# Optimization experiments

Measured on AMD Instinct MI355X. Metric: run time of the kernel, lower is better.

The kernel has to match this reference:

```python
"""Hybrid diffusion / flow-matching backbone: DEPTH layers over latent tokens with an un-noised context prefix.

Inputs:  x (BATCH, SEQ, D_MODEL) latent tokens on a row-major grid of width GRID_W,
         c (BATCH, D_MODEL) conditioning vector, ctx (BATCH, CTX_LEN, D_MODEL) context tokens,
         c_ctx (D_MODEL,) learned conditioning vector for context tokens, plus per-layer weights.
Output:  (BATCH, SEQ, D_MODEL) latent stream after DEPTH layers.

Each layer (same weights for context and latent tokens, adaLN modulation from SiLU(c) or SiLU(c_ctx)):
  1. macaron half-step SwiGLU FFN (residual weight 1/2, adaLN gate)
  2. parallel token mixers on one normalised input through ONE combined input projection:
       A: grouped-query attention, QK-RMSNorm, 2-D axial rotary (latent only), 128-query block sweep
       B: differential attention (two softmax maps, learned lambda, per-head RMSNorm, (1-lambda_init))
       C: Fourier mixing: real part of 2-D DFT over (positions, group channels) per channel group
     each branch -> D_MODEL, merged by per-channel sigmoid gates (one per branch), one output projection
  3. macaron half-step SwiGLU FFN
Latent queries attend in one softmax to all latent keys plus all context keys; context queries attend
only to context keys; the Fourier mixer treats context and latent as separate sequences.
"""
import math
import jax, jax.numpy as jnp
from jax import lax

D_MODEL = 1024
BATCH = 2
SEQ = 8192
DEPTH = 2

GRID_W = 64
CTX_LEN = 256
HEAD_DIM = 64
A_HEADS = 8
A_KV_HEADS = 2
A_GROUP = A_HEADS // A_KV_HEADS
B_HEADS = 4
B_V_DIM = 2 * HEAD_DIM
C_GROUPS = 4
C_GROUP_DIM = 128
N_BRANCH = 3
BRANCH_W = 512
A_Q_W = A_HEADS * HEAD_DIM
A_KV_W = A_KV_HEADS * HEAD_DIM
B_QK_W = B_HEADS * 2 * HEAD_DIM
B_V_W = B_HEADS * B_V_DIM
C_W = C_GROUPS * C_GROUP_DIM
GATE_W = N_BRANCH * D_MODEL
IN_W = A_Q_W + 2 * A_KV_W + 2 * B_QK_W + B_V_W + C_W + GATE_W
D_FF = ((8 * D_MODEL // 3 + 127) // 128) * 128
N_MOD = 9
Q_BLOCK = 128
ROPE_THETA = 10000.0
EPS = 1e-6


def rmsnorm(x, g):
    xf = x.astype(jnp.float32)
    y = xf * lax.rsqrt(jnp.mean(xf * xf, axis=-1, keepdims=True) + EPS)
    return (y * g.astype(jnp.float32)).astype(x.dtype)


def modulate(x, shift, scale):
    return x * (1 + scale[:, None, :]) + shift[:, None, :]


def swiglu(x, wi, wo):
    g, u = jnp.split(x @ wi, 2, axis=-1)
    return (jax.nn.silu(g) * u) @ wo


def ffn_half(h, m, k, g_norm, wi, wo):
    hn = modulate(rmsnorm(h, g_norm), m[3 * k], m[3 * k + 1])
    return h + 0.5 * m[3 * k + 2][:, None, :] * swiglu(hn, wi, wo)


def axial_rope(n_tok):
    rows = n_tok // GRID_W
    row = jnp.repeat(jnp.arange(rows, dtype=jnp.float32), GRID_W)
    col = jnp.tile(jnp.arange(GRID_W, dtype=jnp.float32), rows)
    n_freq = HEAD_DIM // 4
    inv = jnp.power(ROPE_THETA, -jnp.arange(n_freq, dtype=jnp.float32) / n_freq)
    ang = jnp.concatenate([row[:, None] * inv, col[:, None] * inv], axis=-1)
    return jnp.cos(ang), jnp.sin(ang)


def apply_rope(x, cos, sin):
    shp = (1, x.shape[1]) + (1,) * (x.ndim - 3) + (x.shape[-1] // 2,)
    cs = cos.reshape(shp).astype(x.dtype)
    sn = sin.reshape(shp).astype(x.dtype)
    x1, x2 = jnp.split(x, 2, axis=-1)
    return jnp.concatenate([x1 * cs - x2 * sn, x1 * sn + x2 * cs], axis=-1)


def split_projection(z):
    sizes = (A_Q_W, A_KV_W, A_KV_W, B_QK_W, B_QK_W, B_V_W, C_W)
    idx = []
    o = 0
    for s in sizes:
        o += s
        idx.append(o)
    return jnp.split(z, idx, axis=-1)


def project_tokens(hn, w_in, qk_g, cos, sin):
    bn, n = hn.shape[:2]
    qa, ka, va, qb, kb, vb, uc, gl = split_projection(hn @ w_in)
    qa = rmsnorm(qa.reshape(bn, n, A_KV_HEADS, A_GROUP, HEAD_DIM), qk_g[0])
    ka = rmsnorm(ka.reshape(bn, n, A_KV_HEADS, HEAD_DIM), qk_g[1])
    va = va.reshape(bn, n, A_KV_HEADS, HEAD_DIM)
    qb = rmsnorm(qb.reshape(bn, n, B_HEADS, 2, HEAD_DIM), qk_g[2])
    kb = rmsnorm(kb.reshape(bn, n, B_HEADS, 2, HEAD_DIM), qk_g[3])
    vb = vb.reshape(bn, n, B_HEADS, B_V_DIM)
    if cos is not None:
        qa = apply_rope(qa, cos, sin)
        ka = apply_rope(ka, cos, sin)
        qb = apply_rope(qb, cos, sin)
        kb = apply_rope(kb, cos, sin)
    uc = uc.reshape(bn, n, C_GROUPS, C_GROUP_DIM)
    return qa, ka, va, qb, kb, vb, uc, gl


def gqa_attend(q, k, v):
    s = jnp.einsum('bqhgd,bkhd->bhgqk', q.astype(jnp.float32) * HEAD_DIM ** -0.5, k.astype(jnp.float32))
    p = jax.nn.softmax(s, axis=-1)
    return jnp.einsum('bhgqk,bkhd->bqhgd', p.astype(v.dtype), v)


def diff_attend(q, k, v, lam):
    s = jnp.einsum('bqhmd,bkhmd->bhmqk', q.astype(jnp.float32) * HEAD_DIM ** -0.5, k.astype(jnp.float32))
    p = jax.nn.softmax(s, axis=-1)
    p = p[:, :, 0] - lam * p[:, :, 1]
    return jnp.einsum('bhqk,bkhe->bqhe', p.astype(v.dtype), v)


def sweep_query_blocks(fn, q):
    bn, s = q.shape[:2]
    nb = s // Q_BLOCK
    blocks = jnp.moveaxis(q.reshape((bn, nb, Q_BLOCK) + q.shape[2:]), 1, 0)
    out = jnp.moveaxis(lax.map(fn, blocks), 0, 1)
    return out.reshape((bn, s) + out.shape[3:])


def diff_lambda(lp, lam_init):
    lpf = lp.astype(jnp.float32)
    return jnp.exp(jnp.sum(lpf[0] * lpf[1])) - jnp.exp(jnp.sum(lpf[2] * lpf[3])) + lam_init


def fourier_mix(u):
    f = jnp.fft.fft2(u.astype(jnp.float32), axes=(1, 3), norm='ortho')
    return jnp.real(f).astype(u.dtype)


def merge_branches(ya, yb, yc, gl, w_branch, w_out):
    bn, n = ya.shape[:2]
    br = jnp.stack([ya.reshape(bn, n, BRANCH_W), yb.reshape(bn, n, BRANCH_W), yc.reshape(bn, n, BRANCH_W)], axis=2)
    proj = jnp.einsum('bnie,ied->bnid', br, w_branch)
    gates = jax.nn.sigmoid(gl.reshape(bn, n, N_BRANCH, D_MODEL))
    return jnp.sum(gates * proj, axis=2) @ w_out


def setup_inputs(seed: int = 0) -> dict:
    key = jax.random.key(seed)
    ks = jax.random.split(key, 16)
    f32 = jnp.float32
    d = D_MODEL
    x = jax.random.normal(ks[0], (BATCH, SEQ, d), f32)
    c = jax.random.normal(ks[1], (BATCH, d), f32)
    ctx = jax.random.normal(ks[2], (BATCH, CTX_LEN, d), f32)
    c_ctx = jax.random.normal(ks[3], (d,), f32)
    w_ada = jax.random.normal(ks[4], (DEPTH, d, N_MOD * d), f32) * (0.5 * d ** -0.5)
    b_ada = jax.random.normal(ks[5], (DEPTH, N_MOD * d), f32) * 0.02
    norm_g = 1.0 + 0.05 * jax.random.normal(ks[6], (DEPTH, 3, d), f32)
    ffn_wi = jax.random.normal(ks[7], (DEPTH, 2, d, 2 * D_FF), f32) * d ** -0.5
    ffn_wo = jax.random.normal(ks[8], (DEPTH, 2, D_FF, d), f32) * D_FF ** -0.5
    w_in = jax.random.normal(ks[9], (DEPTH, d, IN_W), f32) * d ** -0.5
    qk_g = 1.0 + 0.05 * jax.random.normal(ks[10], (DEPTH, 4, HEAD_DIM), f32)
    diff_lam = 0.1 * jax.random.normal(ks[11], (DEPTH, 4, HEAD_DIM), f32)
    diff_subln_g = 1.0 + 0.05 * jax.random.normal(ks[12], (DEPTH, B_V_DIM), f32)
    w_branch = jax.random.normal(ks[13], (DEPTH, N_BRANCH, BRANCH_W, d), f32) * BRANCH_W ** -0.5
    w_out = jax.random.normal(ks[14], (DEPTH, d, d), f32) * d ** -0.5
    return {"x": x, "c": c, "ctx": ctx, "c_ctx": c_ctx, "w_ada": w_ada, "b_ada": b_ada,
            "norm_g": norm_g, "ffn_wi": ffn_wi, "ffn_wo": ffn_wo, "w_in": w_in, "qk_g": qk_g,
            "diff_lam": diff_lam, "diff_subln_g": diff_subln_g, "w_branch": w_branch, "w_out": w_out}


def reference(x, c, ctx, c_ctx, w_ada, b_ada, norm_g, ffn_wi, ffn_wo, w_in, qk_g,
              diff_lam, diff_subln_g, w_branch, w_out):
    cos, sin = axial_rope(x.shape[1])
    h, hc = x, ctx
    for l in range(DEPTH):
        last = l == DEPTH - 1
        ml = jnp.split(jax.nn.silu(c) @ w_ada[l] + b_ada[l], N_MOD, axis=-1)
        mc = jnp.split(jax.nn.silu(c_ctx)[None] @ w_ada[l] + b_ada[l], N_MOD, axis=-1)

        h = ffn_half(h, ml, 0, norm_g[l, 0], ffn_wi[l, 0], ffn_wo[l, 0])
        hc = ffn_half(hc, mc, 0, norm_g[l, 0], ffn_wi[l, 0], ffn_wo[l, 0])

        hn = modulate(rmsnorm(h, norm_g[l, 1]), ml[3], ml[4])
        hcn = modulate(rmsnorm(hc, norm_g[l, 1]), mc[3], mc[4])
        qa, ka, va, qb, kb, vb, uc, gl = project_tokens(hn, w_in[l], qk_g[l], cos, sin)
        qa_c, ka_c, va_c, qb_c, kb_c, vb_c, uc_c, gl_c = project_tokens(hcn, w_in[l], qk_g[l], None, None)
        lam_init = 0.8 - 0.6 * math.exp(-0.3 * l)
        lam = diff_lambda(diff_lam[l], lam_init)

        ka_all = jnp.concatenate([ka_c, ka], axis=1)
        va_all = jnp.concatenate([va_c, va], axis=1)
        kb_all = jnp.concatenate([kb_c, kb], axis=1)
        vb_all = jnp.concatenate([vb_c, vb], axis=1)
        ya = sweep_query_blocks(lambda qblk: gqa_attend(qblk, ka_all, va_all), qa)
        yb = sweep_query_blocks(lambda qblk: diff_attend(qblk, kb_all, vb_all, lam), qb)
        yb = rmsnorm(yb, diff_subln_g[l]) * (1.0 - lam_init)
        yc = fourier_mix(uc)
        h = h + ml[5][:, None, :] * merge_branches(ya, yb, yc, gl, w_branch[l], w_out[l])

        if not last:
            ya_c = gqa_attend(qa_c, ka_c, va_c)
            yb_c = rmsnorm(diff_attend(qb_c, kb_c, vb_c, lam), diff_subln_g[l]) * (1.0 - lam_init)
            yc_c = fourier_mix(uc_c)
            hc = hc + mc[5][:, None, :] * merge_branches(ya_c, yb_c, yc_c, gl_c, w_branch[l], w_out[l])

        h = ffn_half(h, ml, 2, norm_g[l, 2], ffn_wi[l, 1], ffn_wo[l, 1])
        if not last:
            hc = ffn_half(hc, mc, 2, norm_g[l, 2], ffn_wi[l, 1], ffn_wo[l, 1])
    return h
```

## Files before the change

kernel.hip:

```cpp
#include <hip/hip_runtime.h>
#include <hip/hip_cooperative_groups.h>
#include <hip/hip_bf16.h>
#include <cstdio>
#include <cstdint>
#include <cmath>
namespace cg = cooperative_groups;

namespace pg8 {
#define PG8_LAS __attribute__((address_space(3)))
typedef unsigned short bf16_t;
typedef short bf16x8 __attribute__((ext_vector_type(8)));
typedef float f32x4 __attribute__((ext_vector_type(4)));
typedef unsigned u32x4 __attribute__((ext_vector_type(4)));
constexpr int BM = 256, BK = 64, HALF = 128, HTB = HALF * BK * 2  , STAGE_BYTES = 8 * HTB, NXCD = 8, WGM = 8;

__host__ __device__ __forceinline__ int lds_byte(int r, int c) { const int st = (r >> 4) * 2 + (c >> 5), rr = r & 15, cc = c & 31, ob = rr * 64 + cc * 2; return st * 1024 + (ob ^ (((ob >> 9) & 1) << 5)); }
__host__ __device__ __forceinline__ void stage_rc(int b, int& R, int& C) { const int st = b / 1024, sb = b % 1024, swz = sb ^ (((sb >> 9) & 1) << 5); R = (st >> 1) * 16 + swz / 64; C = (st & 1) * 32 + (swz % 64) / 2; }
__host__ __device__ __forceinline__ int perm32(int rho) { const int n = rho >> 4, i = rho & 15; return 8 * (i >> 2) + 4 * n + (i & 3); }

struct Unit { int pm, pn; };
struct Gemm { const bf16_t* A; const bf16_t* Bt; int M, N, K, lda, ldb; };

struct StaticOrder {
    int nM, nN, nwg, G, c;
    __host__ __device__ void init(int M, int N, int G_, int c_) { nM = M / BM; nN = N / BM; nwg = nM * nN; G = G_; c = c_; }
    __host__ __device__ bool next(int i, Unit& u) const {
        const long L = (long)i * G + c; if (L >= nwg) return false;
        int wgid = (int)L; { const int q = nwg / NXCD, r = nwg % NXCD, xcd = wgid % NXCD, off = wgid / NXCD; wgid = (xcd < r ? xcd * (q + 1) : r * (q + 1) + (xcd - r) * q) + off; }
        const int nig = WGM * nN, gid = wgid / nig, fm = gid * WGM, gsz = (nM - fm) < WGM ? (nM - fm) : WGM;
        u.pm = fm + ((wgid % nig) % gsz); u.pn = (wgid % nig) / gsz; return true;
    }
    __device__ __forceinline__ void a_ready(const Unit&) const {}
    __device__ __forceinline__ void done(const Unit&) const {}
    __device__ __forceinline__ size_t aoff(const Unit&) const { return 0; }
    __device__ __forceinline__ size_t boff(const Unit&) const { return 0; }
};


__device__ __forceinline__ unsigned cvt_pk_bf16(float lo, float hi) { unsigned r; asm volatile("v_cvt_pk_bf16_f32 %0, %1, %2" : "=v"(r) : "v"(lo), "v"(hi)); return r; }
typedef float f32x2 __attribute__((ext_vector_type(2)));

template <class Epi, class Sched, bool ALIGN_EPI = false, bool SP2 = false>
__device__ __forceinline__ void gemm_phase(PG8_LAS unsigned char* lds, const Gemm g, const Sched& S, const Epi& E) {
    int tid_ = threadIdx.x; asm volatile("" : "+v"(tid_)); const int tid = tid_, wid = __builtin_amdgcn_readfirstlane(tid >> 6), lane = tid & 63, wr = wid >> 2, wc = wid & 3, fr = lane & 15, fq = lane >> 4;
    const int K = g.K, nt = K / BK;
    unsigned voffA[2], voffB[2];
#pragma unroll
    for (int i = 0; i < 2; ++i) { int R, C; stage_rc(tid * 16 + i * 8192, R, C); const int Rb = Epi::PERM ? ((R & ~31) + perm32(R & 31)) : R;
        voffA[i] = (unsigned)(R * g.lda + C) * 2u; voffB[i] = (unsigned)(Rb * g.ldb + C) * 2u; }
    const size_t kstep = (size_t)(BK * 2);
    const size_t hstepA = (size_t)HALF * g.lda * 2, hstepB = (size_t)HALF * g.ldb * 2;
    const size_t tstepA = 2 * hstepA, tstepB = 2 * hstepB;
    const unsigned ldsw = (unsigned)wid * 1024u;
    const int aoff = lds_byte(wr * 64 + fr, fq * 8), boff = lds_byte(wc * 32 + fr, fq * 8);
#define PG8_SA(b, h) (((b) * 2 + (h)) * HTB)
#define PG8_SB(b, h) ((4 + (b) * 2 + (h)) * HTB)
#define PG8_STAGE(bufoff, gbase, voff) do { _Pragma("unroll") for (int _i = 0; _i < 2; ++_i) \
        __builtin_amdgcn_global_load_lds((const unsigned*)((const char*)(gbase) + (voff)[_i]), (PG8_LAS unsigned*)(lds + (bufoff) + ldsw + _i * 8192), 16, 0, 0); } while (0)
#define PG8_LDA(dst, b, h) do { _Pragma("unroll") for (int m = 0; m < 4; ++m) _Pragma("unroll") for (int k = 0; k < 2; ++k) dst[m][k] = *(const PG8_LAS bf16x8*)(lds + PG8_SA(b, h) + aoff + m * 2048 + k * 1024); } while (0)
#define PG8_LDB(dst, b, h) do { _Pragma("unroll") for (int n = 0; n < 2; ++n) _Pragma("unroll") for (int k = 0; k < 2; ++k) dst[n][k] = *(const PG8_LAS bf16x8*)(lds + PG8_SB(b, h) + boff + n * 2048 + k * 1024); } while (0)
#define PG8_MMA(ai, bj, At, Bt) do { __builtin_amdgcn_s_setprio(1); _Pragma("unroll") for (int m = 0; m < 4; ++m) _Pragma("unroll") for (int n = 0; n < 2; ++n) _Pragma("unroll") for (int k = 0; k < 2; ++k) \
        acc[ai][bj][m][n] = __builtin_amdgcn_mfma_f32_16x16x32_bf16(Bt[n][k], At[m][k], acc[ai][bj][m][n], 0, 0, 0); __builtin_amdgcn_s_setprio(0); } while (0)
#define PG8_WAIT_V(n) asm volatile("s_waitcnt vmcnt(" #n ")" ::: "memory")
#define PG8_WAIT_L(n) asm volatile("s_waitcnt lgkmcnt(" #n ")" ::: "memory")
#define PG8_BAR __builtin_amdgcn_s_barrier()
#define PG8_SCHED __builtin_amdgcn_sched_barrier(0)
    Unit cur, nxt; int ui = 0;
    if (!S.next(0, cur)) return;
    f32x4 acc[2][2][4][2];
#pragma unroll
    for (int a = 0; a < 2; ++a)
#pragma unroll
        for (int b = 0; b < 2; ++b)
#pragma unroll
            for (int m = 0; m < 4; ++m)
#pragma unroll
                for (int n = 0; n < 2; ++n) acc[a][b][m][n] = (f32x4){0.f, 0.f, 0.f, 0.f};
    bf16x8 At[4][2], B0[2][2], B1[2][2];
    const char* cA = (const char*)g.A + (size_t)cur.pm * tstepA + S.aoff(cur); const char* cB = (const char*)g.Bt + (size_t)cur.pn * tstepB + S.boff(cur);
    S.a_ready(cur);
    if constexpr (SP2) {
        PG8_STAGE(PG8_SB(0, 0), cB, voffB); PG8_STAGE(PG8_SB(0, 1), cB + hstepB, voffB); PG8_STAGE(PG8_SA(0, 0), cA, voffA); PG8_STAGE(PG8_SA(0, 1), cA + hstepA, voffA);
        if (wr == 1) PG8_BAR;
        PG8_WAIT_V(2); PG8_BAR;
        PG8_STAGE(PG8_SB(1, 0), cB + kstep, voffB); PG8_STAGE(PG8_SA(1, 0), cA + kstep, voffA); PG8_STAGE(PG8_SB(1, 1), cB + hstepB + kstep, voffB);
        PG8_WAIT_V(6); PG8_BAR;
    } else {
        PG8_STAGE(PG8_SB(0, 0), cB, voffB); PG8_STAGE(PG8_SA(0, 0), cA, voffA); PG8_STAGE(PG8_SB(0, 1), cB + hstepB, voffB); PG8_STAGE(PG8_SA(0, 1), cA + hstepA, voffA);
        if (wr == 1) PG8_BAR;
        PG8_WAIT_V(4); PG8_BAR;
        PG8_STAGE(PG8_SB(1, 0), cB + kstep, voffB); PG8_STAGE(PG8_SA(1, 0), cA + kstep, voffA); PG8_STAGE(PG8_SB(1, 1), cB + hstepB + kstep, voffB);
        PG8_WAIT_V(6); PG8_BAR;
    }
    for (;;) {
        const bool has_next = S.next(ui + 1, nxt);
        const char* nA = has_next ? (const char*)g.A + (size_t)nxt.pm * tstepA + S.aoff(nxt) : cA; const char* nB = has_next ? (const char*)g.Bt + (size_t)nxt.pn * tstepB + S.boff(nxt) : cB;
        for (int t = 0; t < nt; t += 2) {
            const bool last = (t == nt - 2);
            const char* a1 = cA + (size_t)(t + 1) * kstep;
            const char* a2 = last ? nA : cA + (size_t)(t + 2) * kstep; const char* b2 = last ? nB : cB + (size_t)(t + 2) * kstep;
            const char* a3 = a2 + kstep; const char* b3 = b2 + kstep;
            if (last && has_next) S.a_ready(nxt);
            if constexpr (SP2) {
            PG8_LDB(B0, 0, 0); PG8_LDB(B1, 0, 1); PG8_SCHED; PG8_LDA(At, 0, 0); PG8_STAGE(PG8_SA(1, 1), a1 + hstepA, voffA);
            PG8_WAIT_V(8); PG8_WAIT_L(0); PG8_BAR; PG8_MMA(0, 0, At, B0); PG8_MMA(0, 1, At, B1); PG8_BAR; PG8_SCHED;
            PG8_LDA(At, 0, 1); PG8_STAGE(PG8_SB(0, 0), b2, voffB); PG8_STAGE(PG8_SB(0, 1), b2 + hstepB, voffB); PG8_STAGE(PG8_SA(0, 0), a2, voffA);
            PG8_WAIT_V(8); PG8_WAIT_L(0); PG8_BAR; PG8_MMA(1, 0, At, B0); PG8_MMA(1, 1, At, B1); PG8_BAR; PG8_SCHED;
            PG8_LDB(B0, 1, 0); PG8_LDB(B1, 1, 1); PG8_SCHED; PG8_LDA(At, 1, 0); PG8_STAGE(PG8_SA(0, 1), a2 + hstepA, voffA);
            PG8_WAIT_V(8); PG8_WAIT_L(0); PG8_BAR; PG8_MMA(0, 0, At, B0); PG8_MMA(0, 1, At, B1); PG8_BAR; PG8_SCHED;
            PG8_LDA(At, 1, 1); PG8_STAGE(PG8_SB(1, 0), b3, voffB); PG8_STAGE(PG8_SB(1, 1), b3 + hstepB, voffB); PG8_STAGE(PG8_SA(1, 0), a3, voffA);
            PG8_WAIT_V(8); PG8_WAIT_L(0); PG8_BAR; PG8_MMA(1, 0, At, B0); PG8_MMA(1, 1, At, B1); PG8_BAR; PG8_SCHED;
            } else {
            PG8_LDB(B0, 0, 0); PG8_SCHED; PG8_LDA(At, 0, 0); PG8_STAGE(PG8_SA(1, 1), a1 + hstepA, voffA);
            PG8_WAIT_L(8); PG8_BAR; PG8_WAIT_L(0); PG8_MMA(0, 0, At, B0); PG8_BAR; PG8_SCHED;
            PG8_LDB(B1, 0, 1); PG8_STAGE(PG8_SB(0, 0), b2, voffB);
            PG8_BAR; PG8_WAIT_L(0); PG8_MMA(0, 1, At, B1); PG8_BAR;
            PG8_LDA(At, 0, 1); PG8_STAGE(PG8_SA(0, 0), a2, voffA);
            PG8_BAR; PG8_WAIT_L(0); PG8_MMA(1, 0, At, B0); PG8_BAR; PG8_SCHED;
            PG8_STAGE(PG8_SB(0, 1), b2 + hstepB, voffB);
            PG8_WAIT_V(6); PG8_BAR; PG8_MMA(1, 1, At, B1); PG8_BAR;
            PG8_LDB(B0, 1, 0); PG8_SCHED; PG8_LDA(At, 1, 0); PG8_STAGE(PG8_SA(0, 1), a2 + hstepA, voffA);
            PG8_WAIT_L(8); PG8_BAR; PG8_WAIT_L(0); PG8_MMA(0, 0, At, B0); PG8_BAR; PG8_SCHED;
            PG8_LDB(B1, 1, 1); PG8_STAGE(PG8_SB(1, 0), b3, voffB);
            PG8_BAR; PG8_WAIT_L(0); PG8_MMA(0, 1, At, B1); PG8_BAR;
            PG8_LDA(At, 1, 1); PG8_STAGE(PG8_SA(1, 0), a3, voffA);
            PG8_BAR; PG8_WAIT_L(0); PG8_MMA(1, 0, At, B0); PG8_BAR; PG8_SCHED;
            PG8_STAGE(PG8_SB(1, 1), b3 + hstepB, voffB);
            PG8_WAIT_V(6); PG8_BAR; PG8_MMA(1, 1, At, B1); PG8_BAR;
            }
        }
        if constexpr (ALIGN_EPI) { if (wr == 0) PG8_BAR; }
        if constexpr (!Epi::AFTER_DRAIN) { E(acc, cur, wr, wc, fr, fq); S.done(cur); }
        if (!has_next) break;
#pragma unroll
        for (int a = 0; a < 2; ++a)
#pragma unroll
            for (int b = 0; b < 2; ++b)
#pragma unroll
                for (int m = 0; m < 4; ++m)
#pragma unroll
                    for (int n = 0; n < 2; ++n) acc[a][b][m][n] = (f32x4){0.f, 0.f, 0.f, 0.f};
        cur = nxt; cA = nA; cB = nB; ++ui;
        if constexpr (ALIGN_EPI) { if (wr == 1) PG8_BAR; }
    }
    PG8_WAIT_V(0);
    if constexpr (!ALIGN_EPI) { if (wr == 0) PG8_BAR; }
    PG8_BAR;
    if constexpr (Epi::AFTER_DRAIN) { E.fused(acc, cur, wr, wc, fr, fq, lds, wid, lane); S.done(cur); }
#undef PG8_SA
#undef PG8_SB
#undef PG8_STAGE
#undef PG8_LDA
#undef PG8_LDB
#undef PG8_MMA
#undef PG8_WAIT_V
#undef PG8_WAIT_L
#undef PG8_BAR
#undef PG8_SCHED
}
}


namespace attn_body {
using bf16=__hip_bfloat16;
using bf16x8=__attribute__((ext_vector_type(8)))short;
using s16x4=__attribute__((ext_vector_type(4)))short;
using f32x16=__attribute__((ext_vector_type(16)))float;
using u32x4=__attribute__((ext_vector_type(4)))unsigned;
constexpr int D=64;
constexpr int NW=8,QBLK=32,QB=QBLK*NW,KVBLK=64;
constexpr int ATTN_UNIT_ROWS=QB;
__device__ __forceinline__ int crow(int r,int hi){return (r&3)+8*(r>>2)+4*hi;}
#define SBAR() __builtin_amdgcn_sched_barrier(0)
constexpr int NSLOT=3, SLOTB=8192;
constexpr int LDS_K=0, LDS_V=NSLOT*SLOTB, LDS_WS=2*NSLOT*SLOTB, LDS_OST=LDS_WS+NW*64*4, LDS_BYTES=LDS_OST+NW*4096;
constexpr float C2=0.125f*1.4426950408889634f;
__device__ __forceinline__ void glds16(const void*gsrc,unsigned lds_dst){unsigned keep;
  asm volatile("s_mov_b32 %0, m0\n\ts_mov_b32 m0, %2\n\ts_nop 0\n\tglobal_load_lds_dwordx4 %1, off\n\ts_mov_b32 m0, %0":"=&s"(keep):"v"(gsrc),"s"(lds_dst):"memory");}
__device__ __forceinline__ float max3f(float a,float b,float c){float r;asm("v_max3_f32 %0, %1, %2, %3":"=v"(r):"v"(a),"v"(b),"v"(c));return r;}
__device__ __forceinline__ float max2f(float a,float b){float r;asm("v_max_f32_e32 %0, %1, %2":"=v"(r):"v"(a),"v"(b));return r;}
__device__ __forceinline__ float fadd_s(float a,float b){float r;asm("v_add_f32_e32 %0, %1, %2":"=v"(r):"v"(a),"v"(b));return r;}
__device__ __forceinline__ float fsub_s(float a,float b){float r;asm("v_sub_f32_e32 %0, %1, %2":"=v"(r):"v"(a),"v"(b));return r;}
typedef float f32x2_t __attribute__((ext_vector_type(2))); typedef __bf16 bf16x2_t __attribute__((ext_vector_type(2)));
__device__ __forceinline__ unsigned cvtpk_s(float lo,float hi){f32x2_t v={lo,hi};bf16x2_t b=__builtin_convertvector(v,bf16x2_t);return __builtin_bit_cast(unsigned,b);}
#define WAIT_BAR(N) asm volatile("s_waitcnt vmcnt(" #N ") lgkmcnt(0)\n\ts_barrier":::"memory")

__device__ __forceinline__ void qkt(f32x16&p0,f32x16&p1,const char*Kslot,const bf16x8*qr,const f32x16&negm,int r32,int hi){
  const char*kb=Kslot+hi*1024+r32*16;
  #pragma unroll
  for(int d0=0;d0<4;++d0){
    const bf16x8 b0=*reinterpret_cast<const bf16x8*>(kb+d0*2048);
    const bf16x8 b1=*reinterpret_cast<const bf16x8*>(kb+d0*2048+512);
    if(d0==0){p0=__builtin_amdgcn_mfma_f32_32x32x16_bf16(b0,qr[0],negm,0,0,0);p1=__builtin_amdgcn_mfma_f32_32x32x16_bf16(b1,qr[0],negm,0,0,0);}
    else{p0=__builtin_amdgcn_mfma_f32_32x32x16_bf16(b0,qr[d0],p0,0,0,0);p1=__builtin_amdgcn_mfma_f32_32x32x16_bf16(b1,qr[d0],p1,0,0,0);}}
}
typedef __attribute__((address_space(3))) const char* lds_cptr;
typedef short v4i16_t __attribute__((ext_vector_type(4)));
__device__ __forceinline__ void kload8(bf16x8*kf,lds_cptr kp){
  kf[0]=*(const __attribute__((address_space(3))) bf16x8*)(kp);      kf[1]=*(const __attribute__((address_space(3))) bf16x8*)(kp+512);
  kf[2]=*(const __attribute__((address_space(3))) bf16x8*)(kp+2048); kf[3]=*(const __attribute__((address_space(3))) bf16x8*)(kp+2560);
  kf[4]=*(const __attribute__((address_space(3))) bf16x8*)(kp+4096); kf[5]=*(const __attribute__((address_space(3))) bf16x8*)(kp+4608);
  kf[6]=*(const __attribute__((address_space(3))) bf16x8*)(kp+6144); kf[7]=*(const __attribute__((address_space(3))) bf16x8*)(kp+6656);
}
__device__ __forceinline__ void kload2(bf16x8*kf,lds_cptr kp,int j){ kf[2*j]=*(const __attribute__((address_space(3))) bf16x8*)(kp+j*2048); kf[2*j+1]=*(const __attribute__((address_space(3))) bf16x8*)(kp+j*2048+512); }
__device__ __forceinline__ s16x4 vtr(lds_cptr p){ return __builtin_bit_cast(s16x4,__builtin_amdgcn_ds_read_tr16_b64_v4i16((__attribute__((address_space(3))) v4i16_t*)p)); }
__device__ __forceinline__ float rowmax(const f32x16&p0,const f32x16&p1){
  float a=max3f(p0[0],p0[1],p1[0]),b=max3f(p0[2],p0[3],p1[1]);a=max3f(a,p1[2],p1[3]);
  #pragma unroll
  for(int r=4;r<16;r+=4){a=max3f(a,p0[r],p0[r+1]);b=max3f(b,p0[r+2],p0[r+3]);a=max3f(a,p1[r],p1[r+1]);b=max3f(b,p1[r+2],p1[r+3]);}
  const float m=max2f(a,b);
  auto rr=__builtin_amdgcn_permlane32_swap(__float_as_uint(m),__float_as_uint(m),false,false);
  return max2f(__uint_as_float(rr[0]),__uint_as_float(rr[1]));
}
__device__ __forceinline__ void pv(f32x16*o,int vb,bf16x8 pa0,bf16x8 pa1,bf16x8 pa2,bf16x8 pa3){
  #pragma unroll
  for(int d0=0;d0<2;++d0){s16x4 lo[4],hi[4];
    #pragma unroll
    for(int ks=0;ks<4;++ks){
      asm volatile("ds_read_b64_tr_b16 %0,%1 offset:%c2":"=&v"(lo[ks]):"v"(vb),"i"(d0*4096+ks*1024):"memory");
      asm volatile("ds_read_b64_tr_b16 %0,%1 offset:%c2":"=&v"(hi[ks]):"v"(vb),"i"(d0*4096+ks*1024+512):"memory");}
    asm volatile("s_waitcnt lgkmcnt(0)":::"memory");SBAR();
    #define PK(k) (bf16x8){lo[k][0],lo[k][1],lo[k][2],lo[k][3],hi[k][0],hi[k][1],hi[k][2],hi[k][3]}
    o[d0]=__builtin_amdgcn_mfma_f32_32x32x16_bf16(pa0,PK(0),o[d0],0,0,0);
    o[d0]=__builtin_amdgcn_mfma_f32_32x32x16_bf16(pa1,PK(1),o[d0],0,0,0);
    o[d0]=__builtin_amdgcn_mfma_f32_32x32x16_bf16(pa2,PK(2),o[d0],0,0,0);
    o[d0]=__builtin_amdgcn_mfma_f32_32x32x16_bf16(pa3,PK(3),o[d0],0,0,0);
    #undef PK
  }
}

#ifndef ATTN_STORE16
#define ATTN_STORE16(p,v) (*(u32x4*)(p)=(v))
#endif
template<int THRL> __device__ __forceinline__ void attn_unit(const bf16*Q0,int ldq,const bf16*__restrict__ Kh,int ldk,const bf16*__restrict__ Vh,int ldv,bf16*O0,int ldo,int NT,char*shm){
  int tid_=threadIdx.x; asm volatile("":"+v"(tid_)); const int tid=tid_,lane=tid&63,r32=lane&31,hi=lane>>5; const int wid=__builtin_amdgcn_readfirstlane(tid>>6);
  const bf16*Qw=Q0+(long)(wid*QBLK)*ldq;
  const unsigned lds0=(unsigned)(uintptr_t)shm;
  float*wsf=(float*)(shm+LDS_WS)+wid*64;
  const bf16*ksrc=Kh+(long)lane*ldk+wid*8;
  const bf16*vsrc=Vh+(long)(16*(wid&3)+(lane>>2))*ldv+(wid>>2)*32+(lane&3)*8;
  const unsigned kdst=lds0+LDS_K+wid*1024, vdst=lds0+LDS_V+wid*1024;
  #define DMA_K(t,slot) glds16(ksrc+(long)(t)*KVBLK*ldk,(unsigned)__builtin_amdgcn_readfirstlane(kdst+(slot)))
  #define DMA_V(t,slot) glds16(vsrc+(long)(t)*KVBLK*ldv,(unsigned)__builtin_amdgcn_readfirstlane(vdst+(slot)))
  const int vb0=(int)(lds0+LDS_V)+((lane>>4)&1)*32+(lane&3)*8+(4*hi+((lane&15)>>2))*64;
  const char*Kbase=shm+LDS_K; bf16x8 kf[8];
  const lds_cptr shm3=(lds_cptr)shm; const lds_cptr kp0=shm3+LDS_K+hi*1024+r32*16; const lds_cptr vp0=shm3+LDS_V+((lane>>4)&1)*32+(lane&3)*8+(4*hi+((lane&15)>>2))*64;
  DMA_K(0,0);DMA_V(0,0);DMA_K(1,SLOTB);
  bf16x8 qr[4];
  #pragma unroll
  for(int d0=0;d0<4;++d0)qr[d0]=*reinterpret_cast<const bf16x8*>(&Qw[(long)r32*ldq+d0*16+hi*8]);
  float mhat=0.f,l_reg=0.f;f32x16 o[2];o[0]=f32x16{};o[1]=f32x16{};f32x16 negm=f32x16{};asm volatile("":"+v"(negm));
  #define CMASK(P0,P1,t) do{}while(0)
  bool resc=false;
  #define START(P0,P1) do{ const float rm=rowmax(P0,P1); resc=false; \
    { const float dl=rm; mhat=fadd_s(mhat,dl); \
      _Pragma("unroll") for(int r=0;r<16;++r){P0[r]=fsub_s(P0[r],dl);P1[r]=fsub_s(P1[r],dl);} \
      _Pragma("unroll") for(int r=0;r<16;++r)negm[r]=-mhat; asm volatile("":"+v"(negm)); } \
    _Pragma("unroll") for(int r=0;r<16;++r)P0[r]=__builtin_amdgcn_exp2f(P0[r]); }while(0)
  #define RESC() do{ if(resc){ asm volatile("s_waitcnt lgkmcnt(0)":::"memory"); \
      _Pragma("unroll") for(int d_=0;d_<2;++d_) _Pragma("unroll") for(int r=0;r<16;++r)o[d_][r]*=wsf[crow(r,hi)]; } }while(0)
  f32x16 pA0,pA1,pB0,pB1;
  int sl_prev=0,sl_cur=0,sl_next=SLOTB;
  #define ROT() do{sl_prev=sl_cur;sl_cur=sl_next;sl_next=(sl_next==(NSLOT-1)*SLOTB)?0:sl_next+SLOTB;}while(0)
  DMA_K(2,2*SLOTB);
  WAIT_BAR(3);
  qkt(pA0,pA1,Kbase,qr,negm,r32,hi);asm volatile("s_nop 15\n\ts_nop 7":"+v"(pA0),"+v"(pA1));CMASK(pA0,pA1,0);
  START(pA0,pA1);
  _Pragma("unroll") for(int r=0;r<16;++r)pA1[r]=__builtin_amdgcn_exp2f(pA1[r]);
  WAIT_BAR(0);
  DMA_K(3,0);DMA_V(1,SLOTB);
  ROT();
  kload8(kf,kp0+sl_cur);
  WAIT_BAR(2);
  s16x4 vlo[8],vhi[8]; u32x4 pw0,pw1,pw2,pw3;
  #define PKW(P,B) cvtpk_s(P[B],P[B+1])
  #define PAF(k) __builtin_bit_cast(bf16x8,pw##k)
  #define VFR(i) (bf16x8){vlo[i][0],vlo[i][1],vlo[i][2],vlo[i][3],vhi[i][0],vhi[i][1],vhi[i][2],vhi[i][3]}
  #define PIN(x) asm volatile("":"+v"(x))
  #define MX3(a,b,c) __builtin_fmaxf(__builtin_fmaxf((a),(b)),(c))
  #define GAPA(MF,A0,A1,A2,A3,W0,W1,PW) do{ MF; sacc+=A0; sacc+=A1; sacc+=A2; sacc+=A3; PIN(sacc); W0; W1; PIN(PW); SBAR(); }while(0)
  #define EX(v) __builtin_amdgcn_exp2f(v)
  #define GAPB(MF,X,B) do{ MF; X[B]=EX(X[B]); X[B+1]=EX(X[B+1]); X[B+2]=EX(X[B+2]); X[B+3]=EX(X[B+3]); PIN(X); SBAR(); }while(0)
  #define VRD(i) do{ vlo[i]=vtr(vp_+(((i)>>2)*4096+((i)&3)*1024)); vhi[i]=vtr(vp_+(((i)>>2)*4096+((i)&3)*1024+512)); }while(0)
  #define KRD(G,j) do{ if(G){ kload2(kf,kp0+sl_next,j); SBAR(); } }while(0)
  #define STEP(C0,C1,P0,P1,t,GK,GV,GL) do{ SBAR(); \
    const lds_cptr vp_=vp0+sl_prev; \
    VRD(0); SBAR(); float sacc=(P0[0]+P0[1]); \
    GAPA(C0=__builtin_amdgcn_mfma_f32_32x32x16_bf16(kf[0],qr[0],negm,0,0,0), P0[2],P0[3],P0[4],P0[5],     pw0[0]=PKW(P0,0), pw0[1]=PKW(P0,2), pw0); \
    VRD(4); SBAR(); GAPA(C1=__builtin_amdgcn_mfma_f32_32x32x16_bf16(kf[1],qr[0],negm,0,0,0), P0[6],P0[7],P0[8],P0[9],     pw0[2]=PKW(P0,4), pw0[3]=PKW(P0,6), pw0); \
    VRD(1); SBAR(); GAPA(C0=__builtin_amdgcn_mfma_f32_32x32x16_bf16(kf[2],qr[1],C0,0,0,0),   P0[10],P0[11],P0[12],P0[13], pw1[0]=PKW(P0,8), pw1[1]=PKW(P0,10), pw1); \
    VRD(5); SBAR(); GAPA(C1=__builtin_amdgcn_mfma_f32_32x32x16_bf16(kf[3],qr[1],C1,0,0,0),   P0[14],P0[15],P1[0],P1[1],   pw1[2]=PKW(P0,12),pw1[3]=PKW(P0,14), pw1); \
    VRD(2); SBAR(); GAPA(C0=__builtin_amdgcn_mfma_f32_32x32x16_bf16(kf[4],qr[2],C0,0,0,0),   P1[2],P1[3],P1[4],P1[5],     pw2[0]=PKW(P1,0), pw2[1]=PKW(P1,2), pw2); \
    VRD(6); SBAR(); GAPA(C1=__builtin_amdgcn_mfma_f32_32x32x16_bf16(kf[5],qr[2],C1,0,0,0),   P1[6],P1[7],P1[8],P1[9],     pw2[2]=PKW(P1,4), pw2[3]=PKW(P1,6), pw2); \
    VRD(3); SBAR(); GAPA(C0=__builtin_amdgcn_mfma_f32_32x32x16_bf16(kf[6],qr[3],C0,0,0,0),   P1[10],P1[11],P1[12],P1[13], pw3[0]=PKW(P1,8), pw3[1]=PKW(P1,10), pw3); \
    VRD(7); SBAR(); GAPA(C1=__builtin_amdgcn_mfma_f32_32x32x16_bf16(kf[7],qr[3],C1,0,0,0),   P1[14],P1[15],0.f,0.f,       pw3[2]=PKW(P1,12),pw3[3]=PKW(P1,14), pw3); \
    l_reg+=sacc; \
    if(GK){DMA_K((t)+3,sl_cur);} if(GV){DMA_V((t)+1,sl_next);} \
    CMASK(C0,C1,t); \
    { float a=MX3(C0[0],C0[1],C1[0]),b=MX3(C0[2],C0[3],C1[1]); a=MX3(a,C1[2],C1[3]); \
      _Pragma("unroll") for(int r=4;r<16;r+=4){a=MX3(a,C0[r],C0[r+1]);b=MX3(b,C0[r+2],C0[r+3]);a=MX3(a,C1[r],C1[r+1]);b=MX3(b,C1[r+2],C1[r+3]);} \
      float rm=__builtin_fmaxf(a,b); { auto rr=__builtin_amdgcn_permlane32_swap(__float_as_uint(rm),__float_as_uint(rm),false,false); rm=__builtin_fmaxf(__uint_as_float(rr[0]),__uint_as_float(rr[1])); } \
      resc=false; \
      if(__builtin_expect(__any(rm>(float)THRL),0)){ const float dl=__builtin_fmaxf(rm,0.f); mhat+=dl; \
        _Pragma("unroll") for(int r=0;r<16;++r){C0[r]-=dl;C1[r]-=dl;} \
        _Pragma("unroll") for(int r=0;r<16;++r)negm[r]=-mhat; asm volatile("":"+v"(negm)); \
        const float f=__builtin_amdgcn_exp2f(-dl); l_reg*=f; if(hi==0)wsf[r32]=f; resc=true; } } \
    SBAR(); \
    GAPB(o[0]=__builtin_amdgcn_mfma_f32_32x32x16_bf16(PAF(0),VFR(0),o[0],0,0,0), C0,0); \
    GAPB(o[1]=__builtin_amdgcn_mfma_f32_32x32x16_bf16(PAF(0),VFR(4),o[1],0,0,0), C0,4); \
    KRD(GL,0); GAPB(o[0]=__builtin_amdgcn_mfma_f32_32x32x16_bf16(PAF(1),VFR(1),o[0],0,0,0), C0,8); \
    KRD(GL,1); GAPB(o[1]=__builtin_amdgcn_mfma_f32_32x32x16_bf16(PAF(1),VFR(5),o[1],0,0,0), C0,12); \
    KRD(GL,2); GAPB(o[0]=__builtin_amdgcn_mfma_f32_32x32x16_bf16(PAF(2),VFR(2),o[0],0,0,0), C1,0); \
    KRD(GL,3); GAPB(o[1]=__builtin_amdgcn_mfma_f32_32x32x16_bf16(PAF(2),VFR(6),o[1],0,0,0), C1,4); \
    GAPB(o[0]=__builtin_amdgcn_mfma_f32_32x32x16_bf16(PAF(3),VFR(3),o[0],0,0,0), C1,8); \
    GAPB(o[1]=__builtin_amdgcn_mfma_f32_32x32x16_bf16(PAF(3),VFR(7),o[1],0,0,0), C1,12); \
    }while(0)
  int t=1;
  #undef CMASK
  #define CMASK(P0,P1,t) do{}while(0)
  for(;t+5<NT;t+=2){
    STEP(pB0,pB1,pA0,pA1,t,true,true,true);     WAIT_BAR(2); RESC(); ROT();
    STEP(pA0,pA1,pB0,pB1,t+1,true,true,true);   WAIT_BAR(2); RESC(); ROT();
  }
  #undef CMASK
  #define CMASK(P0,P1,t) do{}while(0)
  #define ENDW(tt) do{ if((tt)+3<NT){WAIT_BAR(2);} else if((tt)+2<NT){WAIT_BAR(1);} else {WAIT_BAR(0);} }while(0)
  for(;t+1<NT;t+=2){
    STEP(pB0,pB1,pA0,pA1,t,(t+3<NT),(t+1<NT),(t+1<NT));       ENDW(t);   RESC(); ROT();
    STEP(pA0,pA1,pB0,pB1,t+1,(t+4<NT),(t+2<NT),(t+2<NT));     ENDW(t+1); RESC(); ROT();
  }
  STEP(pB0,pB1,pA0,pA1,NT-1,false,false,false); RESC();
  { float sacc=pB0[0]+pB0[1]; _Pragma("unroll") for(int r=2;r<16;++r)sacc+=pB0[r]; _Pragma("unroll") for(int r=0;r<16;++r)sacc+=pB1[r]; l_reg+=sacc;
    pw0=(u32x4){PKW(pB0,0),PKW(pB0,2),PKW(pB0,4),PKW(pB0,6)};pw1=(u32x4){PKW(pB0,8),PKW(pB0,10),PKW(pB0,12),PKW(pB0,14)};pw2=(u32x4){PKW(pB1,0),PKW(pB1,2),PKW(pB1,4),PKW(pB1,6)};pw3=(u32x4){PKW(pB1,8),PKW(pB1,10),PKW(pB1,12),PKW(pB1,14)};
    SBAR(); pv(o,vb0+sl_cur,PAF(0),PAF(1),PAF(2),PAF(3)); }
  #undef PKW
  #undef PAF
  #undef VFR
  #undef PIN
  #undef MX3
  #undef GAPA
  #undef GAPB
  #undef EX
  #undef VRD
  #undef KRD
  #undef STEP
  #undef ENDW
  {auto rr=__builtin_amdgcn_permlane32_swap(__float_as_uint(l_reg),__float_as_uint(l_reg),false,false);l_reg=__uint_as_float(rr[0])+__uint_as_float(rr[1]);}
  if(hi==0)wsf[32+r32]=l_reg;asm volatile("s_waitcnt lgkmcnt(0)":::"memory");
  float rli[16];
  #pragma unroll
  for(int r=0;r<16;++r)rli[r]=__builtin_amdgcn_rcpf(wsf[32+crow(r,hi)]);
  bf16*Ow=O0+(long)(wid*QBLK)*ldo;
  { bf16*stg=(bf16*)(shm+LDS_OST)+wid*2048;
    #pragma unroll
    for(int r=0;r<16;++r){const int orow=crow(r,hi);
      #pragma unroll
      for(int d0=0;d0<2;++d0)stg[orow*64+d0*32+r32]=__float2bfloat16(o[d0][r]*rli[r]);}
    asm volatile("s_waitcnt lgkmcnt(0)":::"memory");
    #pragma unroll
    for(int i=0;i<4;++i){const int row=i*8+(lane>>3),ch=lane&7; const u32x4 v=*(const u32x4*)(stg+row*64+ch*8); ATTN_STORE16(Ow+(long)row*ldo+ch*8,v);} }
  asm volatile("s_waitcnt lgkmcnt(0)\n\ts_barrier":::"memory");
  #undef DMA_K
  #undef DMA_V
  #undef CMASK
  #undef START
  #undef RESC
  #undef ROT
}
constexpr int ATTN_LDS_BYTES=LDS_BYTES;
#undef SBAR
#undef WAIT_BAR
}


constexpr int NWAVES = 8;
constexpr int DMODEL = 1024, NBATCH = 2, SEQL = 8192, CTXL = 256, RPB = SEQL + CTXL, MROWS = NBATCH * RPB, NLAYER = 2;
constexpr int DFF = 2816, NUP = 2 * DFF, INW = 5888, ZW = 5376, NMODV = 9, MODW = NMODV * DMODEL;
constexpr int ZQA = 0, ZKA = 512, ZVA = 640, ZQB = 768, ZKB = 1280, ZVB = 1792, ZGATE = 2304;
constexpr int TPB = RPB / 256;
constexpr float EPSN = 1e-6f;
constexpr int HN = 4096;

constexpr size_t MiB = 1u << 20, KiB = 1024;
constexpr size_t WS_CTL = 0, CTL_ZERO_BYTES = 64 * KiB;
constexpr size_t WS_MOD = 1 * MiB;
constexpr size_t WS_CAS256 = 1 * MiB + 512 * KiB;
constexpr size_t WS_HC = 2 * MiB;
constexpr size_t WS_WUP0 = 4 * MiB, WS_WDN0 = 15 * MiB, WS_WUP1 = 20 * MiB + 512 * KiB, WS_WDN1 = 31 * MiB + 512 * KiB;
constexpr size_t WS_WIN = 37 * MiB, WS_WC = 47 * MiB + 512 * KiB, WS_WBR = 48 * MiB + 512 * KiB, WS_WOUT = 51 * MiB + 512 * KiB;
constexpr size_t WS_HN = 54 * MiB;
constexpr size_t WS_Z = 87 * MiB;
constexpr size_t WS_T1T = 261 * MiB;
constexpr size_t WS_T2 = 278 * MiB;
constexpr size_t WS_PQ = 295 * MiB;
constexpr size_t WS_CAS = 311 * MiB;
constexpr size_t WS_END = 343 * MiB;
static_assert(WS_Z + (size_t)MROWS * ZW * 2 <= WS_T1T && WS_HN + (size_t)MROWS * DMODEL * 2 <= WS_Z && WS_WOUT + 2 * MiB <= WS_HN, "ws map");
constexpr int CW_BAR = 4096;
constexpr int CW_Q = 1024;

constexpr int LDS_BYTES = 147456, MISC_OFF = 131072 + 320;

#define GAS __attribute__((address_space(1)))
#define LAS __attribute__((address_space(3)))
typedef unsigned short bf16;
typedef unsigned v4u __attribute__((ext_vector_type(4)));
typedef float f32x4 __attribute__((ext_vector_type(4)));
#define LDS_WAIT() asm volatile("s_waitcnt lgkmcnt(0)" ::: "memory")

__device__ __forceinline__ float bf2f(unsigned v) { return __uint_as_float(v << 16); }
__device__ __forceinline__ float bflo(unsigned w) { return __uint_as_float(w << 16); }
__device__ __forceinline__ float bfhi(unsigned w) { return __uint_as_float(w & 0xffff0000u); }
__device__ __forceinline__ unsigned pk2(float lo, float hi) { return pg8::cvt_pk_bf16(lo, hi); }
__device__ __forceinline__ float fexp(float x) { return __builtin_amdgcn_exp2f(x * 1.4426950408889634f); }
__device__ __forceinline__ float sigm(float x) { return __builtin_amdgcn_rcpf(1.0f + fexp(-x)); }
__device__ __forceinline__ float siluf(float x) { return x * sigm(x); }
__device__ __forceinline__ float wave_sum(float v) {
#pragma unroll
    for (int o = 1; o < 64; o <<= 1) v += __shfl_xor(v, o);
    return v;
}

namespace pg8 {
struct EpiStore {
    static constexpr bool PERM = true, AFTER_DRAIN = false;
    bf16_t* O; int ldc; int sig_from; int rbase, rmul;
    __device__ __forceinline__ void operator()(const f32x4 (&acc)[2][2][4][2], const Unit& u, int wr, int wc, int fr, int fq) const {
        const int row0 = u.pm * BM + wr * 64 + fr, col0 = u.pn * BM + wc * 32 + 8 * fq;
        const bool sg = (u.pn * BM) >= sig_from;
#pragma unroll
        for (int ai = 0; ai < 2; ++ai)
#pragma unroll
            for (int m = 0; m < 4; ++m) { const int row = row0 + ai * HALF + m * 16; bf16_t* rowp = O + (size_t)(rbase + row * rmul) * ldc + col0;
#pragma unroll
                for (int bj = 0; bj < 2; ++bj) { f32x4 v0 = acc[ai][bj][m][0], v1 = acc[ai][bj][m][1];
                    if (sg) { v0[0] = sigm(v0[0]); v0[1] = sigm(v0[1]); v0[2] = sigm(v0[2]); v0[3] = sigm(v0[3]); v1[0] = sigm(v1[0]); v1[1] = sigm(v1[1]); v1[2] = sigm(v1[2]); v1[3] = sigm(v1[3]); }
                    u32x4 w; w.x = cvt_pk_bf16(v0[0], v0[1]); w.y = cvt_pk_bf16(v0[2], v0[3]); w.z = cvt_pk_bf16(v1[0], v1[1]); w.w = cvt_pk_bf16(v1[2], v1[3]);
                    *(u32x4*)(rowp + bj * HALF) = w; } }
    }
};
struct EpiSwiGLU {
    static constexpr bool PERM = true, AFTER_DRAIN = false;
    bf16_t* H; int ldc;
    __device__ __forceinline__ void operator()(const f32x4 (&acc)[2][2][4][2], const Unit& u, int wr, int wc, int fr, int fq) const {
        const int row0 = u.pm * BM + wr * 64 + fr, col0 = u.pn * HALF + wc * 32 + 8 * fq;
#pragma unroll
        for (int ai = 0; ai < 2; ++ai)
#pragma unroll
            for (int m = 0; m < 4; ++m) { const int row = row0 + ai * HALF + m * 16; bf16_t* rowp = H + (size_t)row * ldc + col0;
                const f32x4 g0 = acc[ai][0][m][0], g1 = acc[ai][0][m][1], u0 = acc[ai][1][m][0], u1 = acc[ai][1][m][1];
                u32x4 w; w.x = cvt_pk_bf16(siluf(g0[0]) * u0[0], siluf(g0[1]) * u0[1]); w.y = cvt_pk_bf16(siluf(g0[2]) * u0[2], siluf(g0[3]) * u0[3]);
                w.z = cvt_pk_bf16(siluf(g1[0]) * u1[0], siluf(g1[1]) * u1[1]); w.w = cvt_pk_bf16(siluf(g1[2]) * u1[2], siluf(g1[3]) * u1[3]);
                *(u32x4*)rowp = w; }
    }
};
struct EpiResid {
    static constexpr bool PERM = false, AFTER_DRAIN = false;
    const float* base_lat; const float* base_ctx; float* out_lat; float* out_ctx; const float* gate; float scale;
    __device__ __forceinline__ void operator()(const f32x4 (&acc)[2][2][4][2], const Unit& u, int wr, int wc, int fr, int fq) const {
        const int b = u.pm / 33, w = u.pm % 33; const int set = (w == 0) ? 2 : b;
        const size_t toff = (w == 0) ? (size_t)b * 256 * 1024 : ((size_t)b * 8192 + (size_t)(w - 1) * 256) * 1024;
        const float* base = ((w == 0) ? base_ctx : base_lat) + toff; float* out = ((w == 0) ? out_ctx : out_lat) + toff;
        const int col0 = u.pn * BM + wc * 32 + 4 * fq; const float* gp = gate + set * 9216 + col0;
#pragma unroll
        for (int bj = 0; bj < 2; ++bj)
#pragma unroll
            for (int n = 0; n < 2; ++n) { const f32x4 gv = *(const f32x4*)(gp + bj * HALF + n * 16) * scale;
#pragma unroll
                for (int ai = 0; ai < 2; ++ai) {
#pragma unroll
                    for (int m = 0; m < 4; ++m) { const size_t off = (size_t)(ai * HALF + wr * 64 + m * 16 + fr) * 1024 + col0 + bj * HALF + n * 16;
                        const f32x4 bs = *(const f32x4*)(base + off); *(f32x4*)(out + off) = bs + gv * acc[ai][bj][m][n]; }
                    asm volatile("" ::: "memory"); } }
    }
};
struct EpiMerge {
    static constexpr bool PERM = true, AFTER_DRAIN = false;
    const bf16_t* Z; bf16_t* Mo;
    __device__ __forceinline__ void operator()(const f32x4 (&acc)[2][2][4][2], const Unit& u, int wr, int wc, int fr, int fq) const {
        const int br = u.pn >> 2, ct = u.pn & 3;
        const int row0 = u.pm * BM + wr * 64 + fr, col0 = ct * BM + wc * 32 + 8 * fq;
#pragma unroll
        for (int ai = 0; ai < 2; ++ai)
#pragma unroll
            for (int m = 0; m < 4; ++m) { const int row = row0 + ai * HALF + m * 16; const bf16_t* gp = Z + (size_t)row * 5376 + 2304 + br * 1024 + col0; bf16_t* mp = Mo + (size_t)row * 1024 + col0;
#pragma unroll
                for (int bj = 0; bj < 2; ++bj) { const u32x4 gw = *(const u32x4*)(gp + bj * HALF); const f32x4 a0 = acc[ai][bj][m][0], a1 = acc[ai][bj][m][1];
                    float r0 = __uint_as_float(gw.x << 16) * a0[0], r1 = __uint_as_float(gw.x & 0xffff0000u) * a0[1], r2 = __uint_as_float(gw.y << 16) * a0[2], r3 = __uint_as_float(gw.y & 0xffff0000u) * a0[3];
                    float r4 = __uint_as_float(gw.z << 16) * a1[0], r5 = __uint_as_float(gw.z & 0xffff0000u) * a1[1], r6 = __uint_as_float(gw.w << 16) * a1[2], r7 = __uint_as_float(gw.w & 0xffff0000u) * a1[3];
                    if (br > 0) { const u32x4 ow = *(const u32x4*)(mp + bj * HALF);
                        r0 += __uint_as_float(ow.x << 16); r1 += __uint_as_float(ow.x & 0xffff0000u); r2 += __uint_as_float(ow.y << 16); r3 += __uint_as_float(ow.y & 0xffff0000u);
                        r4 += __uint_as_float(ow.z << 16); r5 += __uint_as_float(ow.z & 0xffff0000u); r6 += __uint_as_float(ow.w << 16); r7 += __uint_as_float(ow.w & 0xffff0000u); }
                    u32x4 w; w.x = cvt_pk_bf16(r0, r1); w.y = cvt_pk_bf16(r2, r3); w.z = cvt_pk_bf16(r4, r5); w.w = cvt_pk_bf16(r6, r7);
                    *(u32x4*)(mp + bj * HALF) = w; } }
    }
};
struct MergeOrder {
    int G, c;
    __device__ bool next(int i, Unit& u) const { const int grp = (i / 3) * G + c; if (grp >= 264) return false; u.pm = grp >> 2; u.pn = (grp & 3) + 4 * (i % 3); return true; }
    __device__ __forceinline__ void a_ready(const Unit&) const {}
    __device__ __forceinline__ void done(const Unit&) const {}
    __device__ __forceinline__ size_t aoff(const Unit& u) const { const int br = u.pn >> 2; return (size_t)(br == 0 ? 0 : (br == 1 ? 768 : 1280)) * 2; }
    __device__ __forceinline__ size_t boff(const Unit&) const { return 0; }
};
struct OneUnit {
    int pm, pn;
    __device__ bool next(int i, Unit& u) const { if (i) return false; u.pm = pm; u.pn = pn; return true; }
    __device__ __forceinline__ void a_ready(const Unit&) const {}
    __device__ __forceinline__ void done(const Unit&) const {}
    __device__ __forceinline__ size_t aoff(const Unit&) const { return 0; }
    __device__ __forceinline__ size_t boff(const Unit&) const { return 0; }
};
}

#define XB_TMO      128
#define XB_XCNT(j)  (256  + 64 * (j))
#define XB_XSUB(j)  (1280 + 64 * (j))
#define XB_XGEN(j)  (2304 + 64 * (j))
#define XB_TOP      3328
#define XB_TOPGEN   3392
#define XCD_BAR_WORDS 3456
#define XB_SPIN_CAP (1u << 18)

__device__ __forceinline__ unsigned xb_ld(unsigned* p)              { return __hip_atomic_load(p, __ATOMIC_RELAXED, __HIP_MEMORY_SCOPE_AGENT); }
__device__ __forceinline__ unsigned xb_add(unsigned* p, unsigned v) { return __hip_atomic_fetch_add(p, v, __ATOMIC_RELAXED, __HIP_MEMORY_SCOPE_AGENT); }
__device__ __forceinline__ unsigned xb_xcc_id() { return (unsigned)__builtin_amdgcn_s_getreg((3 << 11) | 20) & 0xFu; }
#define XB_SPIN(cond, bar) do { unsigned _sp = 0; while (cond) { __builtin_amdgcn_s_sleep(1); \
    if ((++_sp & 255u) == 0u) { if (xb_ld(&(bar)[XB_TMO])) break; if (_sp > XB_SPIN_CAP) { atomicAdd(&(bar)[XB_TMO], 1u); break; } } } } while (0)

struct XcdBarrier {
    unsigned* bar; unsigned x;
    volatile LAS unsigned* st;
};

__device__ __forceinline__ XcdBarrier xcd_barrier_post(unsigned* bar, volatile LAS unsigned* st) {
    XcdBarrier b; b.bar = bar; b.x = xb_xcc_id(); b.st = st;
    if (threadIdx.x == 0) (void)xb_add(&bar[XB_XCNT(b.x)], 1u);
    return b;
}
__device__ __forceinline__ void xcd_barrier_complete(unsigned* bar, unsigned x, unsigned& nloc, unsigned& nx) {
    const unsigned G = gridDim.x * gridDim.y * gridDim.z;
    unsigned sum, cnt, mine, sp = 0u;
    for (;;) {
        sum = 0u; cnt = 0u; mine = 0u;
#pragma unroll
        for (unsigned j = 0; j < 16; ++j) { const unsigned c = xb_ld(&bar[XB_XCNT(j)]); sum += c; cnt += (c > 0u) ? 1u : 0u; mine = (j == x) ? c : mine; }
        if (sum == G) break;
        __builtin_amdgcn_s_sleep(1);
        if ((++sp & 255u) == 0u) { if (xb_ld(&bar[XB_TMO])) break; if (sp > XB_SPIN_CAP) { atomicAdd(&bar[XB_TMO], 1u); break; } }
    }
    nloc = mine > 0u ? mine : 1u; nx = cnt > 0u ? cnt : 1u;
}

__device__ __forceinline__ void xcd_barrier(const XcdBarrier& b) {
    asm volatile("s_waitcnt vmcnt(0)" ::: "memory");
    __syncthreads();
    if (threadIdx.x == 0) {
        unsigned* bar = b.bar;
        __builtin_amdgcn_s_waitcnt(0);
        unsigned nloc = b.st[0], nx = b.st[1];
        if (nloc == 0u) { xcd_barrier_complete(bar, b.x, nloc, nx); b.st[0] = nloc; b.st[1] = nx; }
        const unsigned old = xb_add(&bar[XB_XSUB(b.x)], 1u);
        const unsigned gen = old / nloc;
        if (old + 1u == (gen + 1u) * nloc) {
            __builtin_amdgcn_fence(__ATOMIC_RELEASE, "agent");
            asm volatile("s_waitcnt vmcnt(0)" ::: "memory");
            const unsigned og = xb_add(&bar[XB_TOP], 1u);
            const unsigned tg = og / nx;
            if (og + 1u == (tg + 1u) * nx) xb_add(&bar[XB_TOPGEN], 1u);
            else XB_SPIN(xb_ld(&bar[XB_TOPGEN]) == tg, bar);
            __builtin_amdgcn_fence(__ATOMIC_ACQUIRE, "agent");
            xb_add(&bar[XB_XGEN(b.x)], 1u);
            asm volatile("s_waitcnt vmcnt(0)" ::: "memory");
        } else {
            XB_SPIN(xb_ld(&bar[XB_XGEN(b.x)]) == gen, bar);
            __builtin_amdgcn_fence(__ATOMIC_ACQUIRE, "agent");
            asm volatile("s_waitcnt vmcnt(0)" ::: "memory");
        }
    }
    __syncthreads();
}

struct Frame {
    LAS unsigned char* lds; volatile LAS unsigned* MISC; unsigned* ctl;
    int tid, lane, wave, G, bid;
    const float *x, *c, *ctx, *cctx, *w_ada, *b_ada, *norm_g, *ffn_wi, *ffn_wo, *w_in, *qk_g, *diff_lam, *subln_g, *w_branch, *w_out;
    float* out; unsigned char* ws;
};
#define WSP(T, off) ((T*)(F.ws + (off)))

__device__ __forceinline__ void transpose_item(const float* W, int N, bf16* WT, int ldt, int k0, int n0, int dst_row0, LAS float* scr, int lane) {
#pragma unroll 8
    for (int i = 0; i < 32; ++i) { const int kk = 2 * i + (lane >> 5); scr[kk * 33 + (lane & 31)] = W[(size_t)(k0 + kk) * N + n0 + (lane & 31)]; }
    LDS_WAIT(); asm volatile("" ::: "memory");
    const int c = lane & 7;
#pragma unroll
    for (int j = 0; j < 4; ++j) { const int n = (lane >> 3) + 8 * j; const LAS float* s = scr + (8 * c) * 33 + n;
        v4u o; o.x = pk2(s[0 * 33], s[1 * 33]); o.y = pk2(s[2 * 33], s[3 * 33]); o.z = pk2(s[4 * 33], s[5 * 33]); o.w = pk2(s[6 * 33], s[7 * 33]);
        *(v4u*)(WT + (size_t)(dst_row0 + n) * ldt + k0 + 8 * c) = o; }
    LDS_WAIT(); asm volatile("" ::: "memory");
}
__device__ __forceinline__ void convert_weights(Frame& F, int l) {
    LAS float* scr = (LAS float*)(F.lds + F.wave * 16384);
    const int gw = F.bid * NWAVES + F.wave, NGW = F.G * NWAVES;
    constexpr int I_UP = 16 * 176, I_DN = 44 * 32, I_IN = 16 * 184, I_BR = 8 * 32, I_OUT = 16 * 32;
    constexpr int NITEMS = 2 * I_UP + 2 * I_DN + I_IN + 3 * I_BR + I_OUT;
    const float* wi = F.ffn_wi + (size_t)l * 2 * 1024 * NUP; const float* wo = F.ffn_wo + (size_t)l * 2 * DFF * 1024;
    const float* win = F.w_in + (size_t)l * 1024 * INW; const float* wbr = F.w_branch + (size_t)l * 3 * 512 * 1024; const float* wout = F.w_out + (size_t)l * 1024 * 1024;
    for (int it = gw; it < NITEMS; it += NGW) {
        int r = it;
        if (r < 2 * I_UP) { const int h = r / I_UP; r -= h * I_UP; const int kb = r / 176, nb = r % 176; int n0 = nb * 32; const int isu = n0 >= DFF; const int nn = n0 - isu * DFF;
            transpose_item(wi + (size_t)h * 1024 * NUP, NUP, WSP(bf16, h ? WS_WUP1 : WS_WUP0), 1024, kb * 64, n0, (nn / 128) * 256 + isu * 128 + (nn % 128), scr, F.lane); continue; }
        r -= 2 * I_UP;
        if (r < 2 * I_DN) { const int h = r / I_DN; r -= h * I_DN; const int kb = r / 32, nb = r % 32;
            transpose_item(wo + (size_t)h * DFF * 1024, 1024, WSP(bf16, h ? WS_WDN1 : WS_WDN0), DFF, kb * 64, nb * 32, nb * 32, scr, F.lane); continue; }
        r -= 2 * I_DN;
        if (r < I_IN) { const int kb = r / 184, nb = r % 184; const int n0 = nb * 32;
            if (n0 >= 2304 && n0 < 2816) continue;
            transpose_item(win, INW, WSP(bf16, WS_WIN), 1024, kb * 64, n0, n0 < 2304 ? n0 : n0 - 512, scr, F.lane); continue; }
        r -= I_IN;
        if (r < 3 * I_BR) { const int i = r / I_BR; r -= i * I_BR; const int kb = r / 32, nb = r % 32;
            transpose_item(wbr + (size_t)i * 512 * 1024, 1024, WSP(bf16, WS_WBR), 512, kb * 64, nb * 32, i * 1024 + nb * 32, scr, F.lane); continue; }
        r -= 3 * I_BR;
        { const int kb = r / 32, nb = r % 32; transpose_item(wout, 1024, WSP(bf16, WS_WOUT), 1024, kb * 64, nb * 32, nb * 32, scr, F.lane); }
    }
    {
        const int t = F.bid * 512 + F.tid;
        if (t < 65536) {
            const int jl = t & 63, rest = t >> 6, kc = rest & 127, rj = rest >> 7; const int row = rj * 64 + jl, g = row >> 7, j = row & 127;
            float a[8];
#pragma unroll
            for (int e = 0; e < 8; ++e) a[e] = 0.f;
            const float* wp = win + (size_t)(kc * 8) * INW + 2304 + g * 128;
            for (int c4 = 0; c4 < 32; ++c4) {
                float cs[4];
#pragma unroll
                for (int q = 0; q < 4; ++q) { const int idx = ((c4 * 4 + q) * j) & 127; float sn, co; sincospif((float)idx * (1.0f / 64.0f), &sn, &co); cs[q] = sn + co; }
#pragma unroll
                for (int e = 0; e < 8; ++e) { const f32x4 w = *(const f32x4*)(wp + (size_t)e * INW + c4 * 4); a[e] += w[0] * cs[0] + w[1] * cs[1] + w[2] * cs[2] + w[3] * cs[3]; }
            }
            v4u o; o.x = pk2(a[0], a[1]); o.y = pk2(a[2], a[3]); o.z = pk2(a[4], a[5]); o.w = pk2(a[6], a[7]);
            *(v4u*)(WSP(bf16, WS_WC) + (size_t)row * 1024 + kc * 8) = o;
        }
    }
}
__device__ __forceinline__ void make_cas(Frame& F) {
    const int t0 = F.bid * 512 + F.tid, NT_ = F.G * 512;
    for (int it = t0; it < HN * HN / 8; it += NT_) { const int k = it >> 9, n0 = (it & 511) * 8; float v[8];
#pragma unroll
        for (int e = 0; e < 8; ++e) { const int idx = (k * (n0 + e)) & (HN - 1); float sn, co; sincospif((float)idx * (2.0f / HN), &sn, &co); v[e] = sn + co; }
        v4u o; o.x = pk2(v[0], v[1]); o.y = pk2(v[2], v[3]); o.z = pk2(v[4], v[5]); o.w = pk2(v[6], v[7]);
        *(v4u*)(WSP(bf16, WS_CAS) + (size_t)k * HN + n0) = o; }
    for (int it = t0; it < 256 * 256 / 8; it += NT_) { const int k = it >> 5, n0 = (it & 31) * 8; float v[8];
#pragma unroll
        for (int e = 0; e < 8; ++e) { const int idx = (k * (n0 + e)) & 255; float sn, co; sincospif((float)idx * (1.0f / 128.0f), &sn, &co); v[e] = sn + co; }
        v4u o; o.x = pk2(v[0], v[1]); o.y = pk2(v[2], v[3]); o.z = pk2(v[4], v[5]); o.w = pk2(v[6], v[7]);
        *(v4u*)(WSP(bf16, WS_CAS256) + (size_t)k * 256 + n0) = o; }
}
__device__ __forceinline__ void make_mod(Frame& F) {
    LAS float* red = (LAS float*)F.lds;
    for (int item = F.bid; item < 288; item += F.G) {
        const int l = item / 144, cb = item % 144;
        const int c4 = F.lane & 15, ks = F.lane >> 4, slice = F.wave * 4 + ks;
        const float* W = F.w_ada + (size_t)l * 1024 * MODW + cb * 64 + c4 * 4;
        f32x4 a0 = {0.f, 0.f, 0.f, 0.f}, a1 = a0, a2 = a0;
        for (int r = 0; r < 32; ++r) { const int k = slice * 32 + r; const f32x4 w = *(const f32x4*)(W + (size_t)k * MODW);
            const float s0 = siluf(F.c[k]), s1 = siluf(F.c[1024 + k]), s2 = siluf(F.cctx[k]); a0 += w * s0; a1 += w * s1; a2 += w * s2; }
#pragma unroll
        for (int q = 0; q < 4; ++q) { red[(slice * 3 + 0) * 64 + c4 * 4 + q] = a0[q]; red[(slice * 3 + 1) * 64 + c4 * 4 + q] = a1[q]; red[(slice * 3 + 2) * 64 + c4 * 4 + q] = a2[q]; }
        __syncthreads();
        if (F.tid < 192) { const int set = F.tid >> 6, col = F.tid & 63; float s = 0.f;
            for (int sl = 0; sl < 32; ++sl) s += red[(sl * 3 + set) * 64 + col];
            WSP(float, WS_MOD)[((size_t)l * 3 + set) * MODW + cb * 64 + col] = s + F.b_ada[(size_t)l * MODW + cb * 64 + col]; }
        __syncthreads();
    }
}
__device__ __forceinline__ const float* hrow_ptr(const float* lat, const float* ctxp, int row, int& set) {
    const int b = row / RPB, w = row % RPB;
    if (w < CTXL) { set = 2; return ctxp + ((size_t)b * CTXL + w) * 1024; }
    set = b; return lat + ((size_t)b * SEQL + (w - CTXL)) * 1024;
}
__device__ __forceinline__ void norm_mod(Frame& F, const float* lat, const float* ctxp, const float* g, const float* modl  , int ishift) {
    const int gw = F.bid * NWAVES + F.wave, NGW = F.G * NWAVES;
    for (int row = gw; row < MROWS; row += NGW) {
        int set; const float* hr = hrow_ptr(lat, ctxp, row, set);
        const float* sh = modl + (size_t)set * MODW + ishift * 1024; const float* sc = sh + 1024;
        f32x4 v[4]; float ss = 0.f;
#pragma unroll
        for (int j = 0; j < 4; ++j) { v[j] = *((const f32x4*)hr + F.lane + 64 * j); ss += (v[j][0] * v[j][0] + v[j][1] * v[j][1]) + (v[j][2] * v[j][2] + v[j][3] * v[j][3]); }
        const float rstd = 1.0f / sqrtf(wave_sum(ss) * (1.0f / 1024.0f) + EPSN);
        unsigned long long* o8 = (unsigned long long*)(WSP(bf16, WS_HN) + (size_t)row * 1024) + F.lane;
#pragma unroll
        for (int j = 0; j < 4; ++j) { const f32x4 gg = *((const f32x4*)g + F.lane + 64 * j), s1 = *((const f32x4*)sc + F.lane + 64 * j), s0 = *((const f32x4*)sh + F.lane + 64 * j);
            const f32x4 y = v[j] * rstd * gg * (s1 + 1.0f) + s0;
            o8[64 * j] = (unsigned long long)pk2(y[0], y[1]) | ((unsigned long long)pk2(y[2], y[3]) << 32); }
    }
}
__device__ __forceinline__ void qk_rope(Frame& F, int l) {
    const int gw = F.bid * NWAVES + F.wave, NGW = F.G * NWAVES;
    const float* qg = F.qk_g + (size_t)l * 256;
    const int i = F.lane & 31, half = F.lane >> 5;
    const float inv = exp2f(-(float)(i & 15) * (13.287712379549449f / 16.0f));
    for (int row = gw; row < MROWS; row += NGW) {
        const int w = row % RPB; float cs = 1.f, sn = 0.f;
        if (w >= CTXL) { const int s = w - CTXL; const float pos = (float)((i < 16) ? (s >> 6) : (s & 63)); sincosf(pos * inv, &sn, &cs); }
        bf16* zr = WSP(bf16, WS_Z) + (size_t)row * ZW;
        for (int j = 0; j < 13; ++j) {
            const int hv = 2 * j + half; int col, gsel; bool isq;
            if (hv < 8) { col = ZQA + hv * 64; gsel = 0; isq = true; } else if (hv < 10) { col = ZKA + (hv - 8) * 64; gsel = 1; isq = false; }
            else if (hv < 18) { col = ZQB + (hv - 10) * 64; gsel = 2; isq = true; } else { col = ZKB + (hv - 18) * 64; gsel = 3; isq = false; }
            const float x1 = bf2f(zr[col + i]), x2 = bf2f(zr[col + i + 32]);
            float ss = x1 * x1 + x2 * x2;
#pragma unroll
            for (int o = 1; o < 32; o <<= 1) ss += __shfl_xor(ss, o);
            const float rstd = 1.0f / sqrtf(ss * (1.0f / 64.0f) + EPSN);
            const float y1 = x1 * rstd * qg[gsel * 64 + i], y2 = x2 * rstd * qg[gsel * 64 + i + 32];
            float o1 = y1 * cs - y2 * sn, o2 = y1 * sn + y2 * cs;
            if (isq) { o1 *= attn_body::C2; o2 *= attn_body::C2; }
            const unsigned pw = pk2(o1, o2);
            zr[col + i] = (bf16)(pw & 0xffffu); zr[col + i + 32] = (bf16)(pw >> 16);
        }
    }
}
__device__ __forceinline__ void make_pq(Frame& F) {
    const int t0 = F.bid * 512 + F.tid, NT_ = F.G * 512;
    const bf16* T1 = WSP(bf16, WS_T1T); bf16* PQ = WSP(bf16, WS_PQ);
    for (int it = t0; it < 2 * 512 * HN; it += NT_) {
        const int n = it & (HN - 1), col = (it >> 12) & 511, b = it >> 21;
        const bf16* xr = T1 + (size_t)col * MROWS + b * RPB + CTXL;
        const int nm = (HN - n) & (HN - 1);
        const float x0 = bf2f(xr[n]), x1 = bf2f(xr[n + HN]), y0 = bf2f(xr[nm]), y1 = bf2f(xr[nm + HN]);
        float sn, co, snm, com; sincospif((float)n * (1.0f / HN), &sn, &co); sincospif((float)nm * (1.0f / HN), &snm, &com);
        const float p = x0 + x1, q = (x0 - x1) * co + (y0 - y1) * snm;
        PQ[((size_t)(b * 2 + 0) * 512 + col) * HN + n] = (bf16)(pk2(p, 0.f) & 0xffffu);
        PQ[((size_t)(b * 2 + 1) * 512 + col) * HN + n] = (bf16)(pk2(q, 0.f) & 0xffffu);
    }
}
__device__ __forceinline__ void post_mix(Frame& F, int l) {
    const int gw = F.bid * NWAVES + F.wave, NGW = F.G * NWAVES;
    const float lam_init = 0.8f - 0.6f * expf(-0.3f * (float)l);
    const float* dl = F.diff_lam + (size_t)l * 256;
    const float s1 = wave_sum(dl[F.lane] * dl[64 + F.lane]), s2 = wave_sum(dl[128 + F.lane] * dl[192 + F.lane]);
    const float lam = expf(s1) - expf(s2) + lam_init;
    const float* sg = F.subln_g + (size_t)l * 128 + (F.lane & 15) * 8;
    float gsc[8];
#pragma unroll
    for (int e = 0; e < 8; ++e) gsc[e] = sg[e] * (1.0f - lam_init);
    const bf16* OB = WSP(bf16, WS_HN); const bf16* T2 = WSP(bf16, WS_T2); bf16* Z = WSP(bf16, WS_Z);
    for (int row = gw; row < MROWS; row += NGW) {
        const int b = row / RPB, w = row % RPB;
        {
            const v4u a = *(const v4u*)(OB + (size_t)row * 1024 + F.lane * 8), c2 = *(const v4u*)(OB + (size_t)row * 1024 + 512 + F.lane * 8);
            float d[8];
            d[0] = bflo(a.x) - lam * bflo(c2.x); d[1] = bfhi(a.x) - lam * bfhi(c2.x); d[2] = bflo(a.y) - lam * bflo(c2.y); d[3] = bfhi(a.y) - lam * bfhi(c2.y);
            d[4] = bflo(a.z) - lam * bflo(c2.z); d[5] = bfhi(a.z) - lam * bfhi(c2.z); d[6] = bflo(a.w) - lam * bflo(c2.w); d[7] = bfhi(a.w) - lam * bfhi(c2.w);
            float ss = 0.f;
#pragma unroll
            for (int e = 0; e < 8; ++e) ss += d[e] * d[e];
#pragma unroll
            for (int o = 1; o < 16; o <<= 1) ss += __shfl_xor(ss, o);
            const float rstd = 1.0f / sqrtf(ss * (1.0f / 128.0f) + EPSN);
            v4u o; o.x = pk2(d[0] * rstd * gsc[0], d[1] * rstd * gsc[1]); o.y = pk2(d[2] * rstd * gsc[2], d[3] * rstd * gsc[3]);
            o.z = pk2(d[4] * rstd * gsc[4], d[5] * rstd * gsc[5]); o.w = pk2(d[6] * rstd * gsc[6], d[7] * rstd * gsc[7]);
            *(v4u*)(Z + (size_t)row * ZW + ZQB + F.lane * 8) = o;
        }
        {
            int mrow; float sc;
            if (w < CTXL) { mrow = b * RPB + ((CTXL - w) & (CTXL - 1)); sc = 0.5f * 0.005524271728019903f; }
            else { const int s = w - CTXL; mrow = b * RPB + CTXL + ((SEQL - s) & (SEQL - 1)); sc = 1.0f / 2048.0f; }
            const int g = F.lane >> 4, j0 = (F.lane & 15) * 8;
            const bf16* rk = T2 + (size_t)row * 512 + g * 128; const v4u mv = *(const v4u*)(T2 + (size_t)mrow * 512 + g * 128 + j0);
            float r[8];
#pragma unroll
            for (int e = 0; e < 8; ++e) r[e] = bf2f(rk[(128 - (j0 + e)) & 127]);
            v4u o; o.x = pk2((r[0] + bflo(mv.x)) * sc, (r[1] + bfhi(mv.x)) * sc); o.y = pk2((r[2] + bflo(mv.y)) * sc, (r[3] + bfhi(mv.y)) * sc);
            o.z = pk2((r[4] + bflo(mv.z)) * sc, (r[5] + bfhi(mv.z)) * sc); o.w = pk2((r[6] + bflo(mv.w)) * sc, (r[7] + bfhi(mv.w)) * sc);
            *(v4u*)(Z + (size_t)row * ZW + ZKB + F.lane * 8) = o;
        }
    }
}
__device__ __forceinline__ void mixer_phase(Frame& F, int l) {
    constexpr int NHL = 128, NHC = 4, NAL = NBATCH * 24 * 32, NAC = NBATCH * 24, TOTAL = NHL + NHC + NAL + NAC;
    unsigned* qctr = F.ctl + CW_Q + 64 * l;
    bf16* Z = WSP(bf16, WS_Z);
    for (;;) {
        if (F.tid == 0) F.MISC[0] = __hip_atomic_fetch_add(qctr, 1u, __ATOMIC_RELAXED, __HIP_MEMORY_SCOPE_AGENT);
        __syncthreads();
        const int it = (int)F.MISC[0];
        __syncthreads();
        if (it >= TOTAL) break;
        if (it < NHL) {
            const int b = it >> 6, r = it & 63, par = r >> 5, r2 = r & 31;
            pg8::Gemm g{WSP(bf16, WS_CAS), WSP(bf16, WS_PQ) + (size_t)(b * 2 + par) * 512 * HN, HN, 512, HN, HN, HN};
            pg8::OneUnit S{r2 >> 1, r2 & 1};
            pg8::EpiStore E{WSP(bf16, WS_T2), 512, 1 << 30, b * RPB + CTXL + par, 2};
            pg8::gemm_phase<pg8::EpiStore, pg8::OneUnit, true, true>(F.lds, g, S, E);
        } else if (it < NHL + NHC) {
            const int r = it - NHL, b = r >> 1;
            pg8::Gemm g{WSP(bf16, WS_CAS256), WSP(bf16, WS_T1T) + (size_t)b * RPB, 256, 512, 256, 256, MROWS};
            pg8::OneUnit S{0, r & 1};
            pg8::EpiStore E{WSP(bf16, WS_T2), 512, 1 << 30, b * RPB, 1};
            pg8::gemm_phase<pg8::EpiStore, pg8::OneUnit, true, true>(F.lds, g, S, E);
        } else {
            int r = it - NHL - NHC, b, hu, qrow, nt;
            if (r < NAL) { const int qb = r & 31; r >>= 5; hu = r % 24; b = r / 24; qrow = b * RPB + CTXL + qb * 256; nt = RPB / 64; }
            else { r -= NAL; hu = r % 24; b = r / 24; qrow = b * RPB; nt = CTXL / 64; }
            const bf16 *Qp, *Kp, *Vp; bf16* Op; int po;
            if (hu < 8) { Qp = Z + ZQA + hu * 64; Kp = Z + ZKA + (hu >> 2) * 64; Vp = Z + ZVA + (hu >> 2) * 64; Op = Z + ZQA + hu * 64; po = ZW; }
            else { const int j = hu - 8, h = j >> 2, mm = (j >> 1) & 1, vh = j & 1; Qp = Z + ZQB + (h * 2 + mm) * 64; Kp = Z + ZKB + (h * 2 + mm) * 64; Vp = Z + ZVB + h * 128 + vh * 64;
                   Op = WSP(bf16, WS_HN) + mm * 512 + h * 128 + vh * 64; po = 1024; }
            const size_t kv0 = (size_t)b * RPB;
            attn_body::attn_unit<8>((const attn_body::bf16*)(Qp + (size_t)qrow * ZW), ZW, (const attn_body::bf16*)(Kp + kv0 * ZW), ZW, (const attn_body::bf16*)(Vp + kv0 * ZW), ZW,
                                    (attn_body::bf16*)(Op + (size_t)qrow * po), po, nt, (char*)F.lds);
        }
    }
}

#ifndef MK_PER_PHASE
#define MK_PER_PHASE 0
#endif
constexpr int NPHASE = 1 + 13 * NLAYER;
struct Args { const float* in[15]; float* out; unsigned char* ws; int ph_lo, ph_hi; };
__device__ __forceinline__ void load_frame(Frame& F) {
    const __attribute__((address_space(4))) Args* a = (const __attribute__((address_space(4))) Args*)__builtin_amdgcn_kernarg_segment_ptr();
    asm volatile("" : "+s"(a));
    extern __shared__ __attribute__((aligned(16))) unsigned char lds_raw[];
    F.lds = (LAS unsigned char*)lds_raw; F.MISC = (volatile LAS unsigned*)(F.lds + MISC_OFF);
    int t = threadIdx.x; asm volatile("" : "+v"(t));
    F.tid = t; F.lane = t & 63; F.wave = __builtin_amdgcn_readfirstlane(t >> 6); F.G = gridDim.x; F.bid = blockIdx.x;
    F.x = a->in[0]; F.c = a->in[1]; F.ctx = a->in[2]; F.cctx = a->in[3]; F.w_ada = a->in[4]; F.b_ada = a->in[5]; F.norm_g = a->in[6]; F.ffn_wi = a->in[7];
    F.ffn_wo = a->in[8]; F.w_in = a->in[9]; F.qk_g = a->in[10]; F.diff_lam = a->in[11]; F.subln_g = a->in[12]; F.w_branch = a->in[13]; F.w_out = a->in[14];
    F.out = a->out; F.ws = a->ws; F.ctl = (unsigned*)(a->ws + WS_CTL);
}
#ifndef MK_MASK
#define MK_MASK 0xffffffffu
#endif
#define EN(j) (((MK_MASK) >> (j)) & 1u)
__device__ __forceinline__ void seam_barrier() {
    const __attribute__((address_space(4))) Args* a = (const __attribute__((address_space(4))) Args*)__builtin_amdgcn_kernarg_segment_ptr();
    asm volatile("" : "+s"(a));
    extern __shared__ __attribute__((aligned(16))) unsigned char lds_raw[];
    XcdBarrier b; b.bar = (unsigned*)(a->ws + WS_CTL) + CW_BAR; b.x = xb_xcc_id(); b.st = (volatile LAS unsigned*)((LAS unsigned char*)lds_raw + MISC_OFF) + 8;
    xcd_barrier(b);
}
#define LF() Frame F; load_frame(F); float* hlat = F.out; float* hctx = WSP(float, WS_HC); const float* modl = WSP(float, WS_MOD) + (size_t)l * 3 * MODW; const float* ng = F.norm_g + (size_t)l * 3 * 1024; \
    const float* slat = (l == 0) ? F.x : hlat; const float* sctx = (l == 0) ? F.ctx : hctx; (void)hlat; (void)hctx; (void)modl; (void)ng; (void)slat; (void)sctx
__global__ void __launch_bounds__(NWAVES * 64, 2) mk_fwd(Args args) {
    cg::grid_group grid = cg::this_grid();
    const int lo = args.ph_lo, hi = args.ph_hi;
    if (hi - lo > 1) {
        extern __shared__ __attribute__((aligned(16))) unsigned char lds_raw[];
        volatile LAS unsigned* misc = (volatile LAS unsigned*)((LAS unsigned char*)lds_raw + MISC_OFF);
        if (threadIdx.x < 32) misc[threadIdx.x] = 0u;
        __syncthreads();
        (void)xcd_barrier_post((unsigned*)(args.ws + WS_CTL) + CW_BAR, misc + 8);
    }
#define IN(k) (lo <= (k) && (k) < hi)
#define SEAM(k) do { if (IN(k) && IN((k) + 1)) { if ((k) == 0) grid.sync(); else seam_barrier(); } } while (0)
    if (EN(0) && IN(0)) { const int l = 0; LF(); make_mod(F); convert_weights(F, 0); make_cas(F); }
    SEAM(0);
    for (int l = 0; l < NLAYER; ++l) {
        const int p0 = 1 + 13 * l;
        if (EN(1) && IN(p0 + 0)) { LF(); if (l > 0) convert_weights(F, l); norm_mod(F, slat, sctx, ng, modl, 0); }
        SEAM(p0 + 0);
        if (EN(2) && IN(p0 + 1)) { LF(); pg8::Gemm g{WSP(bf16, WS_HN), WSP(bf16, WS_WUP0), MROWS, NUP, 1024, 1024, 1024}; pg8::StaticOrder S; S.init(MROWS, NUP, F.G, F.bid);
            pg8::EpiSwiGLU E{WSP(bf16, WS_Z), DFF}; pg8::gemm_phase<pg8::EpiSwiGLU, pg8::StaticOrder, true, true>(F.lds, g, S, E); }
        SEAM(p0 + 1);
        if (EN(3) && IN(p0 + 2)) { LF(); pg8::Gemm g{WSP(bf16, WS_Z), WSP(bf16, WS_WDN0), MROWS, 1024, DFF, DFF, DFF}; pg8::StaticOrder S; S.init(MROWS, 1024, F.G, F.bid);
            pg8::EpiResid E{slat, sctx, hlat, hctx, modl + 2 * 1024, 0.5f}; pg8::gemm_phase<pg8::EpiResid, pg8::StaticOrder, true, true>(F.lds, g, S, E); }
        SEAM(p0 + 2);
        if (EN(4) && IN(p0 + 3)) { LF(); norm_mod(F, hlat, hctx, ng + 1024, modl, 3); }
        SEAM(p0 + 3);
        if (EN(5) && IN(p0 + 4)) { LF();
            { pg8::Gemm g{WSP(bf16, WS_HN), WSP(bf16, WS_WIN), MROWS, ZW, 1024, 1024, 1024}; pg8::StaticOrder S; S.init(MROWS, ZW, F.G, F.bid);
              pg8::EpiStore E{WSP(bf16, WS_Z), ZW, ZGATE, 0, 1}; pg8::gemm_phase<pg8::EpiStore, pg8::StaticOrder, true, true>(F.lds, g, S, E); }
            { pg8::Gemm g{WSP(bf16, WS_WC), WSP(bf16, WS_HN), 512, MROWS, 1024, 1024, 1024}; pg8::StaticOrder S; S.init(512, MROWS, F.G, F.G - 1 - F.bid);
              pg8::EpiStore E{WSP(bf16, WS_T1T), MROWS, 1 << 30, 0, 1}; pg8::gemm_phase<pg8::EpiStore, pg8::StaticOrder, true, true>(F.lds, g, S, E); }
        }
        SEAM(p0 + 4);
        if (EN(6) && IN(p0 + 5)) { LF(); qk_rope(F, l); make_pq(F); }
        SEAM(p0 + 5);
        if (EN(7) && IN(p0 + 6)) { LF(); mixer_phase(F, l); }
        SEAM(p0 + 6);
        if (EN(8) && IN(p0 + 7)) { LF(); post_mix(F, l); }
        SEAM(p0 + 7);
        if (EN(9) && IN(p0 + 8)) { LF(); pg8::Gemm g{WSP(bf16, WS_Z), WSP(bf16, WS_WBR), MROWS, 3072, 512, ZW, 512}; pg8::MergeOrder S{F.G, F.bid};
            pg8::EpiMerge E{WSP(bf16, WS_Z), WSP(bf16, WS_HN)}; pg8::gemm_phase<pg8::EpiMerge, pg8::MergeOrder, true, true>(F.lds, g, S, E); }
        SEAM(p0 + 8);
        if (EN(10) && IN(p0 + 9)) { LF(); pg8::Gemm g{WSP(bf16, WS_HN), WSP(bf16, WS_WOUT), MROWS, 1024, 1024, 1024, 1024}; pg8::StaticOrder S; S.init(MROWS, 1024, F.G, F.bid);
            pg8::EpiResid E{hlat, hctx, hlat, hctx, modl + 5 * 1024, 1.0f}; pg8::gemm_phase<pg8::EpiResid, pg8::StaticOrder, true, true>(F.lds, g, S, E); }
        SEAM(p0 + 9);
        if (EN(11) && IN(p0 + 10)) { LF(); norm_mod(F, hlat, hctx, ng + 2048, modl, 6); }
        SEAM(p0 + 10);
        if (EN(12) && IN(p0 + 11)) { LF(); pg8::Gemm g{WSP(bf16, WS_HN), WSP(bf16, WS_WUP1), MROWS, NUP, 1024, 1024, 1024}; pg8::StaticOrder S; S.init(MROWS, NUP, F.G, F.bid);
            pg8::EpiSwiGLU E{WSP(bf16, WS_Z), DFF}; pg8::gemm_phase<pg8::EpiSwiGLU, pg8::StaticOrder, true, true>(F.lds, g, S, E); }
        SEAM(p0 + 11);
        if (EN(13) && IN(p0 + 12)) { LF(); pg8::Gemm g{WSP(bf16, WS_Z), WSP(bf16, WS_WDN1), MROWS, 1024, DFF, DFF, DFF}; pg8::StaticOrder S; S.init(MROWS, 1024, F.G, F.bid);
            pg8::EpiResid E{hlat, hctx, hlat, hctx, modl + 8 * 1024, 0.5f}; pg8::gemm_phase<pg8::EpiResid, pg8::StaticOrder, true, true>(F.lds, g, S, E); }
        SEAM(p0 + 12);
    }
#undef IN
#undef SEAM
}

extern "C" void kernel_launch(void* const* d_in, const int* in_sizes, int n_in, void* d_out, int out_size, void* d_ws, size_t ws_size, hipStream_t stream) {
    static int grid = 0;
    if (grid == 0) {
        if (n_in != 15 || ws_size < WS_END) { fprintf(stderr, "kernel_launch: need 15 inputs and >= %zu bytes of workspace; got n_in %d, ws %zu\n", (size_t)WS_END, n_in, ws_size); grid = -1; return; }
        int dev = 0, cus = 0, per_cu = 0;
        if (hipGetDevice(&dev) != hipSuccess || hipDeviceGetAttribute(&cus, hipDeviceAttributeMultiprocessorCount, dev) != hipSuccess) { grid = -1; return; }
        if (hipFuncSetAttribute((const void*)mk_fwd, hipFuncAttributeMaxDynamicSharedMemorySize, LDS_BYTES) != hipSuccess) { fprintf(stderr, "kernel_launch: hipFuncSetAttribute failed\n"); grid = -1; return; }
        if (hipOccupancyMaxActiveBlocksPerMultiprocessor(&per_cu, (const void*)mk_fwd, NWAVES * 64, LDS_BYTES) != hipSuccess || per_cu < 1) { fprintf(stderr, "kernel_launch: occupancy query says %d\n", per_cu); per_cu = 1; }
        (void)hipGetLastError();
        grid = cus * per_cu;
    }
    if (grid < 0) return;
    (void)hipMemsetAsync((char*)d_ws + WS_CTL, 0, CTL_ZERO_BYTES, stream);
    Args a{};
    for (int i = 0; i < 15; ++i) a.in[i] = (const float*)d_in[i];
    a.out = (float*)d_out; a.ws = (unsigned char*)d_ws;
#if MK_PER_PHASE
    for (int p = 0; p < NPHASE; ++p) { a.ph_lo = p; a.ph_hi = p + 1; hipLaunchKernelGGL(mk_fwd, dim3(grid), dim3(NWAVES * 64), LDS_BYTES, stream, a); }
#else
    a.ph_lo = 0; a.ph_hi = NPHASE;
    void* kargs[] = {&a};
    hipError_t e = hipLaunchCooperativeKernel((const void*)mk_fwd, dim3(grid), dim3(NWAVES * 64), kargs, LDS_BYTES, stream);
    if (e != hipSuccess) fprintf(stderr, "kernel_launch: cooperative launch failed: %s (grid %d)\n", hipGetErrorString(e), grid);
#endif
}
```

Measured before the change: 4.916 ms.

## Split context GEMM rows into split-K atomic tiles, precompute RoPE tables, templatize GEMM shapes

Context rows in the residual GEMMs now go through a split-K schedule whose epilogue accumulates into the context stream with float atomics. Latent rows are scheduled separately, and context work is skipped in the last layer where its output is unused. RoPE cos/sin values are precomputed once into a workspace table instead of calling sincosf per row. GEMM K and leading dimensions become template constants, and thread ids come from an LDS wave table keyed by hardware slot. These changes add atomics traffic, nondeterministic summation order and extra workspace, and change several unrelated pieces at once.

```diff
diff --git a/kernel.hip b/kernel.hip
--- a/kernel.hip
+++ b/kernel.hip
@@ -6,6 +6,16 @@
 #include <cmath>
 namespace cg = cooperative_groups;
 
+#define LAS __attribute__((address_space(3)))
+constexpr int LDS_BYTES = 147456, MISC_OFF = 131072 + 320, WTAB_OFF = MISC_OFF + 128;
+__device__ __forceinline__ int lane_id() { int l; asm volatile("v_mbcnt_lo_u32_b32 %0, -1, 0\n\tv_mbcnt_hi_u32_b32 %0, -1, %0" : "=&v"(l)); return l; }
+__device__ __forceinline__ unsigned hw_slot() { return (unsigned)__builtin_amdgcn_s_getreg((5 << 11) | 4) & 63u; }
+__device__ __forceinline__ int my_tid() {
+    extern __shared__ __attribute__((aligned(16))) unsigned char lds_raw[];
+    const int w = ((volatile LAS int*)((LAS unsigned char*)lds_raw + WTAB_OFF))[hw_slot()];
+    return __builtin_amdgcn_readfirstlane(w) * 64 + lane_id();
+}
+
 namespace pg8 {
 #define PG8_LAS __attribute__((address_space(3)))
 typedef unsigned short bf16_t;
@@ -18,7 +28,7 @@
 __host__ __device__ __forceinline__ void stage_rc(int b, int& R, int& C) { const int st = b / 1024, sb = b % 1024, swz = sb ^ (((sb >> 9) & 1) << 5); R = (st >> 1) * 16 + swz / 64; C = (st & 1) * 32 + (swz % 64) / 2; }
 __host__ __device__ __forceinline__ int perm32(int rho) { const int n = rho >> 4, i = rho & 15; return 8 * (i >> 2) + 4 * n + (i & 3); }
 
-struct Unit { int pm, pn; };
+struct Unit { int pm, pn, kp; };
 struct Gemm { const bf16_t* A; const bf16_t* Bt; int M, N, K, lda, ldb; };
 
 struct StaticOrder {
@@ -40,16 +50,16 @@
 __device__ __forceinline__ unsigned cvt_pk_bf16(float lo, float hi) { unsigned r; asm volatile("v_cvt_pk_bf16_f32 %0, %1, %2" : "=v"(r) : "v"(lo), "v"(hi)); return r; }
 typedef float f32x2 __attribute__((ext_vector_type(2)));
 
-template <class Epi, class Sched, bool ALIGN_EPI = false, bool SP2 = false>
+template <class Epi, class Sched, bool ALIGN_EPI, bool SP2, int TK, int TLDA, int TLDB>
 __device__ __forceinline__ void gemm_phase(PG8_LAS unsigned char* lds, const Gemm g, const Sched& S, const Epi& E) {
-    int tid_ = threadIdx.x; asm volatile("" : "+v"(tid_)); const int tid = tid_, wid = __builtin_amdgcn_readfirstlane(tid >> 6), lane = tid & 63, wr = wid >> 2, wc = wid & 3, fr = lane & 15, fq = lane >> 4;
-    const int K = g.K, nt = K / BK;
+    int tid_ = my_tid(); asm volatile("" : "+v"(tid_)); const int tid = tid_, wid = __builtin_amdgcn_readfirstlane(tid >> 6), lane = tid & 63, wr = wid >> 2, wc = wid & 3, fr = lane & 15, fq = lane >> 4;
+    constexpr int K = TK, nt = K / BK;
     unsigned voffA[2], voffB[2];
 #pragma unroll
     for (int i = 0; i < 2; ++i) { int R, C; stage_rc(tid * 16 + i * 8192, R, C); const int Rb = Epi::PERM ? ((R & ~31) + perm32(R & 31)) : R;
-        voffA[i] = (unsigned)(R * g.lda + C) * 2u; voffB[i] = (unsigned)(Rb * g.ldb + C) * 2u; }
+        voffA[i] = (unsigned)(R * TLDA + C) * 2u; voffB[i] = (unsigned)(Rb * TLDB + C) * 2u; }
     const size_t kstep = (size_t)(BK * 2);
-    const size_t hstepA = (size_t)HALF * g.lda * 2, hstepB = (size_t)HALF * g.ldb * 2;
+    const size_t hstepA = (size_t)HALF * TLDA * 2, hstepB = (size_t)HALF * TLDB * 2;
     const size_t tstepA = 2 * hstepA, tstepB = 2 * hstepB;
     const unsigned ldsw = (unsigned)wid * 1024u;
     const int aoff = lds_byte(wr * 64 + fr, fq * 8), boff = lds_byte(wc * 32 + fr, fq * 8);
@@ -233,7 +243,7 @@
 #define ATTN_STORE16(p,v) (*(u32x4*)(p)=(v))
 #endif
 template<int THRL> __device__ __forceinline__ void attn_unit(const bf16*Q0,int ldq,const bf16*__restrict__ Kh,int ldk,const bf16*__restrict__ Vh,int ldv,bf16*O0,int ldo,int NT,char*shm){
-  int tid_=threadIdx.x; asm volatile("":"+v"(tid_)); const int tid=tid_,lane=tid&63,r32=lane&31,hi=lane>>5; const int wid=__builtin_amdgcn_readfirstlane(tid>>6);
+  int tid_=my_tid(); asm volatile("":"+v"(tid_)); const int tid=tid_,lane=tid&63,r32=lane&31,hi=lane>>5; const int wid=__builtin_amdgcn_readfirstlane(tid>>6);
   const bf16*Qw=Q0+(long)(wid*QBLK)*ldq;
   const unsigned lds0=(unsigned)(uintptr_t)shm;
   float*wsf=(float*)(shm+LDS_WS)+wid*64;
@@ -394,15 +404,14 @@
 constexpr size_t WS_T2 = 278 * MiB;
 constexpr size_t WS_PQ = 295 * MiB;
 constexpr size_t WS_CAS = 311 * MiB;
-constexpr size_t WS_END = 343 * MiB;
+constexpr size_t WS_ROPE = 343 * MiB;
+constexpr size_t WS_END = 345 * MiB;
 static_assert(WS_Z + (size_t)MROWS * ZW * 2 <= WS_T1T && WS_HN + (size_t)MROWS * DMODEL * 2 <= WS_Z && WS_WOUT + 2 * MiB <= WS_HN, "ws map");
 constexpr int CW_BAR = 4096;
 constexpr int CW_Q = 1024;
 
-constexpr int LDS_BYTES = 147456, MISC_OFF = 131072 + 320;
 
 #define GAS __attribute__((address_space(1)))
-#define LAS __attribute__((address_space(3)))
 typedef unsigned short bf16;
 typedef unsigned v4u __attribute__((ext_vector_type(4)));
 typedef float f32x4 __attribute__((ext_vector_type(4)));
@@ -415,9 +424,10 @@
 __device__ __forceinline__ float fexp(float x) { return __builtin_amdgcn_exp2f(x * 1.4426950408889634f); }
 __device__ __forceinline__ float sigm(float x) { return __builtin_amdgcn_rcpf(1.0f + fexp(-x)); }
 __device__ __forceinline__ float siluf(float x) { return x * sigm(x); }
+__device__ __forceinline__ float shfl_xor(float v, int o) { return __builtin_bit_cast(float, __builtin_amdgcn_ds_bpermute((lane_id() ^ o) << 2, __builtin_bit_cast(int, v))); }
 __device__ __forceinline__ float wave_sum(float v) {
 #pragma unroll
-    for (int o = 1; o < 64; o <<= 1) v += __shfl_xor(v, o);
+    for (int o = 1; o < 64; o <<= 1) v += shfl_xor(v, o);
     return v;
 }
 
@@ -425,7 +435,8 @@
 struct EpiStore {
     static constexpr bool PERM = true, AFTER_DRAIN = false;
     bf16_t* O; int ldc; int sig_from; int rbase, rmul;
-    __device__ __forceinline__ void operator()(const f32x4 (&acc)[2][2][4][2], const Unit& u, int wr, int wc, int fr, int fq) const {
+    __device__ __forceinline__ void operator()(const f32x4 (&acc)[2][2][4][2], const Unit& u, int wr, int wc, int fr_, int fq_) const {
+        (void)fr_; (void)fq_; const int ln_ = lane_id(); const int fr = ln_ & 15, fq = ln_ >> 4;
         const int row0 = u.pm * BM + wr * 64 + fr, col0 = u.pn * BM + wc * 32 + 8 * fq;
         const bool sg = (u.pn * BM) >= sig_from;
 #pragma unroll
@@ -442,7 +453,8 @@
 struct EpiSwiGLU {
     static constexpr bool PERM = true, AFTER_DRAIN = false;
     bf16_t* H; int ldc;
-    __device__ __forceinline__ void operator()(const f32x4 (&acc)[2][2][4][2], const Unit& u, int wr, int wc, int fr, int fq) const {
+    __device__ __forceinline__ void operator()(const f32x4 (&acc)[2][2][4][2], const Unit& u, int wr, int wc, int fr_, int fq_) const {
+        (void)fr_; (void)fq_; const int ln_ = lane_id(); const int fr = ln_ & 15, fq = ln_ >> 4;
         const int row0 = u.pm * BM + wr * 64 + fr, col0 = u.pn * HALF + wc * 32 + 8 * fq;
 #pragma unroll
         for (int ai = 0; ai < 2; ++ai)
@@ -454,13 +466,15 @@
                 *(u32x4*)rowp = w; }
     }
 };
-struct EpiResid {
+template <bool ATOMIC> struct EpiResidT {
     static constexpr bool PERM = false, AFTER_DRAIN = false;
     const float* base_lat; const float* base_ctx; float* out_lat; float* out_ctx; const float* gate; float scale;
-    __device__ __forceinline__ void operator()(const f32x4 (&acc)[2][2][4][2], const Unit& u, int wr, int wc, int fr, int fq) const {
+    __device__ __forceinline__ void operator()(const f32x4 (&acc)[2][2][4][2], const Unit& u, int wr, int wc, int fr_, int fq_) const {
+        (void)fr_; (void)fq_; const int ln_ = lane_id(); const int fr = ln_ & 15, fq = ln_ >> 4;
         const int b = u.pm / 33, w = u.pm % 33; const int set = (w == 0) ? 2 : b;
         const size_t toff = (w == 0) ? (size_t)b * 256 * 1024 : ((size_t)b * 8192 + (size_t)(w - 1) * 256) * 1024;
         const float* base = ((w == 0) ? base_ctx : base_lat) + toff; float* out = ((w == 0) ? out_ctx : out_lat) + toff;
+        const int frr = fr;
         const int col0 = u.pn * BM + wc * 32 + 4 * fq; const float* gp = gate + set * 9216 + col0;
 #pragma unroll
         for (int bj = 0; bj < 2; ++bj)
@@ -469,15 +483,37 @@
 #pragma unroll
                 for (int ai = 0; ai < 2; ++ai) {
 #pragma unroll
-                    for (int m = 0; m < 4; ++m) { const size_t off = (size_t)(ai * HALF + wr * 64 + m * 16 + fr) * 1024 + col0 + bj * HALF + n * 16;
-                        const f32x4 bs = *(const f32x4*)(base + off); *(f32x4*)(out + off) = bs + gv * acc[ai][bj][m][n]; }
+                    for (int m = 0; m < 4; ++m) { const unsigned off = (unsigned)(ai * HALF + wr * 64 + m * 16 + frr) * 1024u + (unsigned)(col0 + bj * HALF + n * 16);
+                        if constexpr (ATOMIC) { float one = 1.0f; asm volatile("" : "+v"(one) :: "memory"); const f32x4 v = (gv * one) * acc[ai][bj][m][n]; __attribute__((address_space(1))) float* ap = (__attribute__((address_space(1))) float*)(out + off); (void)__builtin_amdgcn_global_atomic_fadd_f32(ap, v[0]); (void)__builtin_amdgcn_global_atomic_fadd_f32(ap + 1, v[1]); (void)__builtin_amdgcn_global_atomic_fadd_f32(ap + 2, v[2]); (void)__builtin_amdgcn_global_atomic_fadd_f32(ap + 3, v[3]); asm volatile("" ::: "memory"); }
+                        else { const f32x4 bs = *(const f32x4*)(base + off); *(f32x4*)(out + off) = bs + gv * acc[ai][bj][m][n]; } }
                     asm volatile("" ::: "memory"); } }
+    }
+};
+typedef EpiResidT<false> EpiResid;
+struct EpiResidA {
+    static constexpr bool PERM = false, AFTER_DRAIN = false;
+    float* out_ctx; const float* gate; float scale;
+    __device__ __forceinline__ void operator()(const f32x4 (&acc)[2][2][4][2], const Unit& u, int wr, int wc, int fr_, int fq_) const {
+        (void)fr_; (void)fq_; const int ln_ = lane_id(); const int fr = ln_ & 15, fq = ln_ >> 4;
+        const int frr = fr;
+        const int col0 = u.pn * BM + wc * 32 + 4 * fq;
+        __attribute__((address_space(1))) float* out = (__attribute__((address_space(1))) float*)(out_ctx + (size_t)(u.pm ? 1 : 0) * 256 * 1024) + (unsigned)((wr * 64 + frr) * 1024 + col0);
+#pragma unroll
+        for (int bj = 0; bj < 2; ++bj)
+#pragma unroll
+            for (int n = 0; n < 2; ++n) { const f32x4 gv = *(const f32x4*)(gate + col0 + bj * HALF + n * 16) * scale;
+#pragma unroll
+                for (int ai = 0; ai < 2; ++ai)
+#pragma unroll
+                    for (int m = 0; m < 4; ++m) { const f32x4 v = gv * acc[ai][bj][m][n]; __attribute__((address_space(1))) float* ap = out + (ai * HALF + m * 16) * 1024 + bj * HALF + n * 16;
+                        (void)__builtin_amdgcn_global_atomic_fadd_f32(ap, v[0]); (void)__builtin_amdgcn_global_atomic_fadd_f32(ap + 1, v[1]); (void)__builtin_amdgcn_global_atomic_fadd_f32(ap + 2, v[2]); (void)__builtin_amdgcn_global_atomic_fadd_f32(ap + 3, v[3]); } }
     }
 };
 struct EpiMerge {
     static constexpr bool PERM = true, AFTER_DRAIN = false;
     const bf16_t* Z; bf16_t* Mo;
-    __device__ __forceinline__ void operator()(const f32x4 (&acc)[2][2][4][2], const Unit& u, int wr, int wc, int fr, int fq) const {
+    __device__ __forceinline__ void operator()(const f32x4 (&acc)[2][2][4][2], const Unit& u, int wr, int wc, int fr_, int fq_) const {
+        (void)fr_; (void)fq_; const int ln_ = lane_id(); const int fr = ln_ & 15, fq = ln_ >> 4;
         const int br = u.pn >> 2, ct = u.pn & 3;
         const int row0 = u.pm * BM + wr * 64 + fr, col0 = ct * BM + wc * 32 + 8 * fq;
 #pragma unroll
@@ -496,12 +532,29 @@
     }
 };
 struct MergeOrder {
-    int G, c;
-    __device__ bool next(int i, Unit& u) const { const int grp = (i / 3) * G + c; if (grp >= 264) return false; u.pm = grp >> 2; u.pn = (grp & 3) + 4 * (i % 3); return true; }
+    int G, c, lat;
+    __device__ bool next(int i, Unit& u) const { const int grp = (i / 3) * G + c; if (grp >= (lat ? 256 : 264)) return false; int pm = grp >> 2; if (lat) pm = pm + 1 + (pm >= 32); u.pm = pm; u.pn = (grp & 3) + 4 * (i % 3); return true; }
     __device__ __forceinline__ void a_ready(const Unit&) const {}
     __device__ __forceinline__ void done(const Unit&) const {}
     __device__ __forceinline__ size_t aoff(const Unit& u) const { const int br = u.pn >> 2; return (size_t)(br == 0 ? 0 : (br == 1 ? 768 : 1280)) * 2; }
     __device__ __forceinline__ size_t boff(const Unit&) const { return 0; }
+};
+struct LatOrder {
+    StaticOrder so;
+    __device__ void init(int N, int G_, int c_) { so.init(64 * BM, N, G_, c_); }
+    __device__ bool next(int i, Unit& u) const { if (!so.next(i, u)) return false; u.pm = u.pm + 1 + (u.pm >= 32); return true; }
+    __device__ __forceinline__ void a_ready(const Unit&) const {}
+    __device__ __forceinline__ void done(const Unit&) const {}
+    __device__ __forceinline__ size_t aoff(const Unit&) const { return 0; }
+    __device__ __forceinline__ size_t boff(const Unit&) const { return 0; }
+};
+struct CtxSplit {
+    int G, c, KP;
+    __device__ bool next(int i, Unit& u) const { const int s = i * G + c; if (s >= 8 * KP) return false; const int t = s / KP; u.pn = t & 3; u.kp = s % KP; u.pm = (t >> 2) * 33; return true; }
+    __device__ __forceinline__ void a_ready(const Unit&) const {}
+    __device__ __forceinline__ void done(const Unit&) const {}
+    __device__ __forceinline__ size_t aoff(const Unit& u) const { return (size_t)u.kp * 512; }
+    __device__ __forceinline__ size_t boff(const Unit& u) const { return (size_t)u.kp * 512; }
 };
 struct OneUnit {
     int pm, pn;
@@ -535,7 +588,7 @@
 
 __device__ __forceinline__ XcdBarrier xcd_barrier_post(unsigned* bar, volatile LAS unsigned* st) {
     XcdBarrier b; b.bar = bar; b.x = xb_xcc_id(); b.st = st;
-    if (threadIdx.x == 0) (void)xb_add(&bar[XB_XCNT(b.x)], 1u);
+    if (my_tid() == 0) (void)xb_add(&bar[XB_XCNT(b.x)], 1u);
     return b;
 }
 __device__ __forceinline__ void xcd_barrier_complete(unsigned* bar, unsigned x, unsigned& nloc, unsigned& nx) {
@@ -555,7 +608,7 @@
 __device__ __forceinline__ void xcd_barrier(const XcdBarrier& b) {
     asm volatile("s_waitcnt vmcnt(0)" ::: "memory");
     __syncthreads();
-    if (threadIdx.x == 0) {
+    if (my_tid() == 0) {
         unsigned* bar = b.bar;
         __builtin_amdgcn_s_waitcnt(0);
         unsigned nloc = b.st[0], nx = b.st[1];
@@ -680,7 +733,7 @@
     if (w < CTXL) { set = 2; return ctxp + ((size_t)b * CTXL + w) * 1024; }
     set = b; return lat + ((size_t)b * SEQL + (w - CTXL)) * 1024;
 }
-__device__ __forceinline__ void norm_mod(Frame& F, const float* lat, const float* ctxp, const float* g, const float* modl  , int ishift) {
+__device__ __forceinline__ void norm_mod(Frame& F, const float* lat, const float* ctxp, const float* g, const float* modl  , int ishift, float* copy_ctx = nullptr) {
     const int gw = F.bid * NWAVES + F.wave, NGW = F.G * NWAVES;
     for (int row = gw; row < MROWS; row += NGW) {
         int set; const float* hr = hrow_ptr(lat, ctxp, row, set);
@@ -689,6 +742,9 @@
 #pragma unroll
         for (int j = 0; j < 4; ++j) { v[j] = *((const f32x4*)hr + F.lane + 64 * j); ss += (v[j][0] * v[j][0] + v[j][1] * v[j][1]) + (v[j][2] * v[j][2] + v[j][3] * v[j][3]); }
         const float rstd = 1.0f / sqrtf(wave_sum(ss) * (1.0f / 1024.0f) + EPSN);
+        if (copy_ctx != nullptr && set == 2) { f32x4* cp = (f32x4*)(copy_ctx + (hr - ctxp)) + F.lane;
+#pragma unroll
+            for (int j = 0; j < 4; ++j) cp[64 * j] = v[j]; }
         unsigned long long* o8 = (unsigned long long*)(WSP(bf16, WS_HN) + (size_t)row * 1024) + F.lane;
 #pragma unroll
         for (int j = 0; j < 4; ++j) { const f32x4 gg = *((const f32x4*)g + F.lane + 64 * j), s1 = *((const f32x4*)sc + F.lane + 64 * j), s0 = *((const f32x4*)sh + F.lane + 64 * j);
@@ -696,29 +752,45 @@
             o8[64 * j] = (unsigned long long)pk2(y[0], y[1]) | ((unsigned long long)pk2(y[2], y[3]) << 32); }
     }
 }
+__device__ __forceinline__ void make_rope(Frame& F) {
+    const int t0 = F.bid * 512 + F.tid, NT_ = F.G * 512;
+    float* ct = WSP(float, WS_ROPE); float* st = ct + SEQL * 32;
+    for (int it = t0; it < SEQL * 32; it += NT_) { const int s = it >> 5, i = it & 31;
+        const float inv = exp2f(-(float)(i & 15) * (13.287712379549449f / 16.0f));
+        const float pos = (float)((i < 16) ? (s >> 6) : (s & 63)); float sn, cs; sincosf(pos * inv, &sn, &cs); ct[it] = cs; st[it] = sn; }
+}
 __device__ __forceinline__ void qk_rope(Frame& F, int l) {
     const int gw = F.bid * NWAVES + F.wave, NGW = F.G * NWAVES;
     const float* qg = F.qk_g + (size_t)l * 256;
-    const int i = F.lane & 31, half = F.lane >> 5;
-    const float inv = exp2f(-(float)(i & 15) * (13.287712379549449f / 16.0f));
+    const float* ct = WSP(float, WS_ROPE); const float* st = ct + SEQL * 32;
     for (int row = gw; row < MROWS; row += NGW) {
-        const int w = row % RPB; float cs = 1.f, sn = 0.f;
-        if (w >= CTXL) { const int s = w - CTXL; const float pos = (float)((i < 16) ? (s >> 6) : (s & 63)); sincosf(pos * inv, &sn, &cs); }
-        bf16* zr = WSP(bf16, WS_Z) + (size_t)row * ZW;
-        for (int j = 0; j < 13; ++j) {
-            const int hv = 2 * j + half; int col, gsel; bool isq;
+        const int w = row % RPB; bf16* zr = WSP(bf16, WS_Z) + (size_t)row * ZW;
+#pragma unroll
+        for (int pass = 0; pass < 2; ++pass) {
+            const int q = pass * 64 + F.lane; const bool act = q < 104; const int hv = act ? (q >> 2) : 0, c = q & 3;
+            int col, gsel; bool isq;
             if (hv < 8) { col = ZQA + hv * 64; gsel = 0; isq = true; } else if (hv < 10) { col = ZKA + (hv - 8) * 64; gsel = 1; isq = false; }
             else if (hv < 18) { col = ZQB + (hv - 10) * 64; gsel = 2; isq = true; } else { col = ZKB + (hv - 18) * 64; gsel = 3; isq = false; }
-            const float x1 = bf2f(zr[col + i]), x2 = bf2f(zr[col + i + 32]);
-            float ss = x1 * x1 + x2 * x2;
-#pragma unroll
-            for (int o = 1; o < 32; o <<= 1) ss += __shfl_xor(ss, o);
+            const v4u lo = *(const v4u*)(zr + col + 8 * c), hi = *(const v4u*)(zr + col + 32 + 8 * c);
+            float x1[8], x2[8];
+            x1[0] = bflo(lo.x); x1[1] = bfhi(lo.x); x1[2] = bflo(lo.y); x1[3] = bfhi(lo.y); x1[4] = bflo(lo.z); x1[5] = bfhi(lo.z); x1[6] = bflo(lo.w); x1[7] = bfhi(lo.w);
+            x2[0] = bflo(hi.x); x2[1] = bfhi(hi.x); x2[2] = bflo(hi.y); x2[3] = bfhi(hi.y); x2[4] = bflo(hi.z); x2[5] = bfhi(hi.z); x2[6] = bflo(hi.w); x2[7] = bfhi(hi.w);
+            float ss = 0.f;
+#pragma unroll
+            for (int e = 0; e < 8; ++e) ss += x1[e] * x1[e] + x2[e] * x2[e];
+            ss += shfl_xor(ss, 1); ss += shfl_xor(ss, 2);
             const float rstd = 1.0f / sqrtf(ss * (1.0f / 64.0f) + EPSN);
-            const float y1 = x1 * rstd * qg[gsel * 64 + i], y2 = x2 * rstd * qg[gsel * 64 + i + 32];
-            float o1 = y1 * cs - y2 * sn, o2 = y1 * sn + y2 * cs;
-            if (isq) { o1 *= attn_body::C2; o2 *= attn_body::C2; }
-            const unsigned pw = pk2(o1, o2);
-            zr[col + i] = (bf16)(pw & 0xffffu); zr[col + i + 32] = (bf16)(pw >> 16);
+            const float sc = isq ? attn_body::C2 : 1.0f;
+            const f32x4 ga = *(const f32x4*)(qg + gsel * 64 + 8 * c), gb = *(const f32x4*)(qg + gsel * 64 + 8 * c + 4), gc = *(const f32x4*)(qg + gsel * 64 + 32 + 8 * c), gd = *(const f32x4*)(qg + gsel * 64 + 36 + 8 * c);
+            f32x4 ca = {1.f, 1.f, 1.f, 1.f}, cb = ca, sa = {0.f, 0.f, 0.f, 0.f}, sb = sa;
+            if (w >= CTXL) { const int s = w - CTXL; ca = *(const f32x4*)(ct + s * 32 + 8 * c); cb = *(const f32x4*)(ct + s * 32 + 8 * c + 4); sa = *(const f32x4*)(st + s * 32 + 8 * c); sb = *(const f32x4*)(st + s * 32 + 8 * c + 4); }
+            float o1[8], o2[8];
+#pragma unroll
+            for (int e = 0; e < 8; ++e) { const float g1 = e < 4 ? ga[e & 3] : gb[e & 3], g2 = e < 4 ? gc[e & 3] : gd[e & 3], cs = e < 4 ? ca[e & 3] : cb[e & 3], sn = e < 4 ? sa[e & 3] : sb[e & 3];
+                const float y1 = x1[e] * rstd * g1, y2 = x2[e] * rstd * g2; o1[e] = (y1 * cs - y2 * sn) * sc; o2[e] = (y1 * sn + y2 * cs) * sc; }
+            if (act) { v4u a, b2; a.x = pk2(o1[0], o1[1]); a.y = pk2(o1[2], o1[3]); a.z = pk2(o1[4], o1[5]); a.w = pk2(o1[6], o1[7]);
+                b2.x = pk2(o2[0], o2[1]); b2.y = pk2(o2[2], o2[3]); b2.z = pk2(o2[4], o2[5]); b2.w = pk2(o2[6], o2[7]);
+                *(v4u*)(zr + col + 8 * c) = a; *(v4u*)(zr + col + 32 + 8 * c) = b2; }
         }
     }
 }
@@ -758,7 +830,7 @@
 #pragma unroll
             for (int e = 0; e < 8; ++e) ss += d[e] * d[e];
 #pragma unroll
-            for (int o = 1; o < 16; o <<= 1) ss += __shfl_xor(ss, o);
+            for (int o = 1; o < 16; o <<= 1) ss += shfl_xor(ss, o);
             const float rstd = 1.0f / sqrtf(ss * (1.0f / 128.0f) + EPSN);
             v4u o; o.x = pk2(d[0] * rstd * gsc[0], d[1] * rstd * gsc[1]); o.y = pk2(d[2] * rstd * gsc[2], d[3] * rstd * gsc[3]);
             o.z = pk2(d[4] * rstd * gsc[4], d[5] * rstd * gsc[5]); o.w = pk2(d[6] * rstd * gsc[6], d[7] * rstd * gsc[7]);
@@ -780,7 +852,8 @@
     }
 }
 __device__ __forceinline__ void mixer_phase(Frame& F, int l) {
-    constexpr int NHL = 128, NHC = 4, NAL = NBATCH * 24 * 32, NAC = NBATCH * 24, TOTAL = NHL + NHC + NAL + NAC;
+    constexpr int NHL = 128, NHC = 4, NAL = NBATCH * 24 * 32, NAC = NBATCH * 24;
+    const int TOTAL = (l == NLAYER - 1) ? NHL + NAL : NHL + NAL + NHC + NAC;
     unsigned* qctr = F.ctl + CW_Q + 64 * l;
     bf16* Z = WSP(bf16, WS_Z);
     for (;;) {
@@ -794,17 +867,17 @@
             pg8::Gemm g{WSP(bf16, WS_CAS), WSP(bf16, WS_PQ) + (size_t)(b * 2 + par) * 512 * HN, HN, 512, HN, HN, HN};
             pg8::OneUnit S{r2 >> 1, r2 & 1};
             pg8::EpiStore E{WSP(bf16, WS_T2), 512, 1 << 30, b * RPB + CTXL + par, 2};
-            pg8::gemm_phase<pg8::EpiStore, pg8::OneUnit, true, true>(F.lds, g, S, E);
-        } else if (it < NHL + NHC) {
-            const int r = it - NHL, b = r >> 1;
+            pg8::gemm_phase<pg8::EpiStore, pg8::OneUnit, true, true, HN, HN, HN>(F.lds, g, S, E);
+        } else if (it >= NHL + NAL && it < NHL + NAL + NHC) {
+            const int r = it - NHL - NAL, b = r >> 1;
             pg8::Gemm g{WSP(bf16, WS_CAS256), WSP(bf16, WS_T1T) + (size_t)b * RPB, 256, 512, 256, 256, MROWS};
             pg8::OneUnit S{0, r & 1};
             pg8::EpiStore E{WSP(bf16, WS_T2), 512, 1 << 30, b * RPB, 1};
-            pg8::gemm_phase<pg8::EpiStore, pg8::OneUnit, true, true>(F.lds, g, S, E);
+            pg8::gemm_phase<pg8::EpiStore, pg8::OneUnit, true, true, 256, 256, MROWS>(F.lds, g, S, E);
         } else {
-            int r = it - NHL - NHC, b, hu, qrow, nt;
+            int r = it - NHL, b, hu, qrow, nt;
             if (r < NAL) { const int qb = r & 31; r >>= 5; hu = r % 24; b = r / 24; qrow = b * RPB + CTXL + qb * 256; nt = RPB / 64; }
-            else { r -= NAL; hu = r % 24; b = r / 24; qrow = b * RPB; nt = CTXL / 64; }
+            else { r -= NAL + NHC; hu = r % 24; b = r / 24; qrow = b * RPB; nt = CTXL / 64; }
             const bf16 *Qp, *Kp, *Vp; bf16* Op; int po;
             if (hu < 8) { Qp = Z + ZQA + hu * 64; Kp = Z + ZKA + (hu >> 2) * 64; Vp = Z + ZVA + (hu >> 2) * 64; Op = Z + ZQA + hu * 64; po = ZW; }
             else { const int j = hu - 8, h = j >> 2, mm = (j >> 1) & 1, vh = j & 1; Qp = Z + ZQB + (h * 2 + mm) * 64; Kp = Z + ZKB + (h * 2 + mm) * 64; Vp = Z + ZVB + h * 128 + vh * 64;
@@ -826,7 +899,7 @@
     asm volatile("" : "+s"(a));
     extern __shared__ __attribute__((aligned(16))) unsigned char lds_raw[];
     F.lds = (LAS unsigned char*)lds_raw; F.MISC = (volatile LAS unsigned*)(F.lds + MISC_OFF);
-    int t = threadIdx.x; asm volatile("" : "+v"(t));
+    int t = my_tid(); asm volatile("" : "+v"(t));
     F.tid = t; F.lane = t & 63; F.wave = __builtin_amdgcn_readfirstlane(t >> 6); F.G = gridDim.x; F.bid = blockIdx.x;
     F.x = a->in[0]; F.c = a->in[1]; F.ctx = a->in[2]; F.cctx = a->in[3]; F.w_ada = a->in[4]; F.b_ada = a->in[5]; F.norm_g = a->in[6]; F.ffn_wi = a->in[7];
     F.ffn_wo = a->in[8]; F.w_in = a->in[9]; F.qk_g = a->in[10]; F.diff_lam = a->in[11]; F.subln_g = a->in[12]; F.w_branch = a->in[13]; F.w_out = a->in[14];
@@ -848,34 +921,39 @@
 __global__ void __launch_bounds__(NWAVES * 64, 2) mk_fwd(Args args) {
     cg::grid_group grid = cg::this_grid();
     const int lo = args.ph_lo, hi = args.ph_hi;
-    if (hi - lo > 1) {
+    {
         extern __shared__ __attribute__((aligned(16))) unsigned char lds_raw[];
         volatile LAS unsigned* misc = (volatile LAS unsigned*)((LAS unsigned char*)lds_raw + MISC_OFF);
-        if (threadIdx.x < 32) misc[threadIdx.x] = 0u;
+        const int t0 = threadIdx.x;
+        if (t0 < 32) misc[t0] = 0u;
+        if ((t0 & 63) == 0) ((volatile LAS int*)((LAS unsigned char*)lds_raw + WTAB_OFF))[hw_slot()] = t0 >> 6;
         __syncthreads();
-        (void)xcd_barrier_post((unsigned*)(args.ws + WS_CTL) + CW_BAR, misc + 8);
+        if (hi - lo > 1) (void)xcd_barrier_post((unsigned*)(args.ws + WS_CTL) + CW_BAR, misc + 8);
     }
 #define IN(k) (lo <= (k) && (k) < hi)
 #define SEAM(k) do { if (IN(k) && IN((k) + 1)) { if ((k) == 0) grid.sync(); else seam_barrier(); } } while (0)
-    if (EN(0) && IN(0)) { const int l = 0; LF(); make_mod(F); convert_weights(F, 0); make_cas(F); }
+    if (EN(0) && IN(0)) { const int l = 0; LF(); make_mod(F); convert_weights(F, 0); make_cas(F); make_rope(F); }
     SEAM(0);
     for (int l = 0; l < NLAYER; ++l) {
         const int p0 = 1 + 13 * l;
-        if (EN(1) && IN(p0 + 0)) { LF(); if (l > 0) convert_weights(F, l); norm_mod(F, slat, sctx, ng, modl, 0); }
+        if (EN(1) && IN(p0 + 0)) { LF(); if (l > 0) convert_weights(F, l); norm_mod(F, slat, sctx, ng, modl, 0, (l == 0) ? hctx : nullptr); }
         SEAM(p0 + 0);
         if (EN(2) && IN(p0 + 1)) { LF(); pg8::Gemm g{WSP(bf16, WS_HN), WSP(bf16, WS_WUP0), MROWS, NUP, 1024, 1024, 1024}; pg8::StaticOrder S; S.init(MROWS, NUP, F.G, F.bid);
-            pg8::EpiSwiGLU E{WSP(bf16, WS_Z), DFF}; pg8::gemm_phase<pg8::EpiSwiGLU, pg8::StaticOrder, true, true>(F.lds, g, S, E); }
+            pg8::EpiSwiGLU E{WSP(bf16, WS_Z), DFF}; pg8::gemm_phase<pg8::EpiSwiGLU, pg8::StaticOrder, true, true, 1024, 1024, 1024>(F.lds, g, S, E); }
         SEAM(p0 + 1);
-        if (EN(3) && IN(p0 + 2)) { LF(); pg8::Gemm g{WSP(bf16, WS_Z), WSP(bf16, WS_WDN0), MROWS, 1024, DFF, DFF, DFF}; pg8::StaticOrder S; S.init(MROWS, 1024, F.G, F.bid);
-            pg8::EpiResid E{slat, sctx, hlat, hctx, modl + 2 * 1024, 0.5f}; pg8::gemm_phase<pg8::EpiResid, pg8::StaticOrder, true, true>(F.lds, g, S, E); }
+        if (EN(3) && IN(p0 + 2)) { LF();
+            { pg8::Gemm g{WSP(bf16, WS_Z), WSP(bf16, WS_WDN0), MROWS, 1024, DFF, DFF, DFF}; pg8::LatOrder S; S.init(1024, F.G, F.bid);
+              pg8::EpiResid E{slat, sctx, hlat, hctx, modl + 2 * 1024, 0.5f}; pg8::gemm_phase<pg8::EpiResid, pg8::LatOrder, true, true, DFF, DFF, DFF>(F.lds, g, S, E); }
+            { pg8::Gemm g{WSP(bf16, WS_Z), WSP(bf16, WS_WDN0), MROWS, 1024, 256, DFF, DFF}; pg8::CtxSplit S{F.G, F.G - 1 - F.bid, DFF / 256};
+              pg8::EpiResidA E{hctx, modl + 2 * MODW + 2 * 1024, 0.5f}; pg8::gemm_phase<pg8::EpiResidA, pg8::CtxSplit, true, true, 256, DFF, DFF>(F.lds, g, S, E); } }
         SEAM(p0 + 2);
         if (EN(4) && IN(p0 + 3)) { LF(); norm_mod(F, hlat, hctx, ng + 1024, modl, 3); }
         SEAM(p0 + 3);
         if (EN(5) && IN(p0 + 4)) { LF();
             { pg8::Gemm g{WSP(bf16, WS_HN), WSP(bf16, WS_WIN), MROWS, ZW, 1024, 1024, 1024}; pg8::StaticOrder S; S.init(MROWS, ZW, F.G, F.bid);
-              pg8::EpiStore E{WSP(bf16, WS_Z), ZW, ZGATE, 0, 1}; pg8::gemm_phase<pg8::EpiStore, pg8::StaticOrder, true, true>(F.lds, g, S, E); }
+              pg8::EpiStore E{WSP(bf16, WS_Z), ZW, ZGATE, 0, 1}; pg8::gemm_phase<pg8::EpiStore, pg8::StaticOrder, true, true, 1024, 1024, 1024>(F.lds, g, S, E); }
             { pg8::Gemm g{WSP(bf16, WS_WC), WSP(bf16, WS_HN), 512, MROWS, 1024, 1024, 1024}; pg8::StaticOrder S; S.init(512, MROWS, F.G, F.G - 1 - F.bid);
-              pg8::EpiStore E{WSP(bf16, WS_T1T), MROWS, 1 << 30, 0, 1}; pg8::gemm_phase<pg8::EpiStore, pg8::StaticOrder, true, true>(F.lds, g, S, E); }
+              pg8::EpiStore E{WSP(bf16, WS_T1T), MROWS, 1 << 30, 0, 1}; pg8::gemm_phase<pg8::EpiStore, pg8::StaticOrder, true, true, 1024, 1024, 1024>(F.lds, g, S, E); }
         }
         SEAM(p0 + 4);
         if (EN(6) && IN(p0 + 5)) { LF(); qk_rope(F, l); make_pq(F); }
@@ -884,19 +962,25 @@
         SEAM(p0 + 6);
         if (EN(8) && IN(p0 + 7)) { LF(); post_mix(F, l); }
         SEAM(p0 + 7);
-        if (EN(9) && IN(p0 + 8)) { LF(); pg8::Gemm g{WSP(bf16, WS_Z), WSP(bf16, WS_WBR), MROWS, 3072, 512, ZW, 512}; pg8::MergeOrder S{F.G, F.bid};
-            pg8::EpiMerge E{WSP(bf16, WS_Z), WSP(bf16, WS_HN)}; pg8::gemm_phase<pg8::EpiMerge, pg8::MergeOrder, true, true>(F.lds, g, S, E); }
+        if (EN(9) && IN(p0 + 8)) { LF(); pg8::Gemm g{WSP(bf16, WS_Z), WSP(bf16, WS_WBR), MROWS, 3072, 512, ZW, 512}; pg8::MergeOrder S{F.G, F.bid, l == NLAYER - 1};
+            pg8::EpiMerge E{WSP(bf16, WS_Z), WSP(bf16, WS_HN)}; pg8::gemm_phase<pg8::EpiMerge, pg8::MergeOrder, true, true, 512, ZW, 512>(F.lds, g, S, E); }
         SEAM(p0 + 8);
-        if (EN(10) && IN(p0 + 9)) { LF(); pg8::Gemm g{WSP(bf16, WS_HN), WSP(bf16, WS_WOUT), MROWS, 1024, 1024, 1024, 1024}; pg8::StaticOrder S; S.init(MROWS, 1024, F.G, F.bid);
-            pg8::EpiResid E{hlat, hctx, hlat, hctx, modl + 5 * 1024, 1.0f}; pg8::gemm_phase<pg8::EpiResid, pg8::StaticOrder, true, true>(F.lds, g, S, E); }
+        if (EN(10) && IN(p0 + 9)) { LF();
+            { pg8::Gemm g{WSP(bf16, WS_HN), WSP(bf16, WS_WOUT), MROWS, 1024, 1024, 1024, 1024}; pg8::LatOrder S; S.init(1024, F.G, F.bid);
+              pg8::EpiResid E{hlat, hctx, hlat, hctx, modl + 5 * 1024, 1.0f}; pg8::gemm_phase<pg8::EpiResid, pg8::LatOrder, true, true, 1024, 1024, 1024>(F.lds, g, S, E); }
+            if (l < NLAYER - 1) { pg8::Gemm g{WSP(bf16, WS_HN), WSP(bf16, WS_WOUT), MROWS, 1024, 256, 1024, 1024}; pg8::CtxSplit S{F.G, F.G - 1 - F.bid, 4};
+              pg8::EpiResidA E{hctx, modl + 2 * MODW + 5 * 1024, 1.0f}; pg8::gemm_phase<pg8::EpiResidA, pg8::CtxSplit, true, true, 256, 1024, 1024>(F.lds, g, S, E); } }
         SEAM(p0 + 9);
         if (EN(11) && IN(p0 + 10)) { LF(); norm_mod(F, hlat, hctx, ng + 2048, modl, 6); }
         SEAM(p0 + 10);
         if (EN(12) && IN(p0 + 11)) { LF(); pg8::Gemm g{WSP(bf16, WS_HN), WSP(bf16, WS_WUP1), MROWS, NUP, 1024, 1024, 1024}; pg8::StaticOrder S; S.init(MROWS, NUP, F.G, F.bid);
-            pg8::EpiSwiGLU E{WSP(bf16, WS_Z), DFF}; pg8::gemm_phase<pg8::EpiSwiGLU, pg8::StaticOrder, true, true>(F.lds, g, S, E); }
+            pg8::EpiSwiGLU E{WSP(bf16, WS_Z), DFF}; pg8::gemm_phase<pg8::EpiSwiGLU, pg8::StaticOrder, true, true, 1024, 1024, 1024>(F.lds, g, S, E); }
         SEAM(p0 + 11);
-        if (EN(13) && IN(p0 + 12)) { LF(); pg8::Gemm g{WSP(bf16, WS_Z), WSP(bf16, WS_WDN1), MROWS, 1024, DFF, DFF, DFF}; pg8::StaticOrder S; S.init(MROWS, 1024, F.G, F.bid);
-            pg8::EpiResid E{hlat, hctx, hlat, hctx, modl + 8 * 1024, 0.5f}; pg8::gemm_phase<pg8::EpiResid, pg8::StaticOrder, true, true>(F.lds, g, S, E); }
+        if (EN(13) && IN(p0 + 12)) { LF();
+            { pg8::Gemm g{WSP(bf16, WS_Z), WSP(bf16, WS_WDN1), MROWS, 1024, DFF, DFF, DFF}; pg8::LatOrder S; S.init(1024, F.G, F.bid);
+              pg8::EpiResid E{hlat, hctx, hlat, hctx, modl + 8 * 1024, 0.5f}; pg8::gemm_phase<pg8::EpiResid, pg8::LatOrder, true, true, DFF, DFF, DFF>(F.lds, g, S, E); }
+            if (l < NLAYER - 1) { pg8::Gemm g{WSP(bf16, WS_Z), WSP(bf16, WS_WDN1), MROWS, 1024, 256, DFF, DFF}; pg8::CtxSplit S{F.G, F.G - 1 - F.bid, DFF / 256};
+              pg8::EpiResidA E{hctx, modl + 2 * MODW + 8 * 1024, 0.5f}; pg8::gemm_phase<pg8::EpiResidA, pg8::CtxSplit, true, true, 256, DFF, DFF>(F.lds, g, S, E); } }
         SEAM(p0 + 12);
     }
 #undef IN
```

Measured after the change: 4.748 ms. 3.4% less time.
